# Kernel tuning notes

Measured on AMD Instinct MI355X. Metric: run time of the kernel, lower is better.

Reference implementation:

```python
"""One inference step of a hybrid autoregressive decoder (DEPTH layers) serving a prompt group and a sample group with the same weights.

Layer: adaLN-modulated RMSNorm -> single combined input projection whose columns are partitioned between a Mamba-2 SSD head group (8 heads) and a multi-head latent attention head group (8 heads) -> per-group transforms -> concat over head groups -> one output projection -> gated residual; adaLN-modulated RMSNorm -> squared-ReLU MLP -> gated residual. Final adaLN-modulated RMSNorm.

Inputs:
  x_prompt (BATCH, SEQ, D_MODEL), x_sample (DEC_BATCH, DEC_SEQ, D_MODEL)
  cache_kv_latent (DEPTH, N_PHYS, PAGE_SIZE, KV_RANK)  paged compressed KV latent (post RMSNorm)
  cache_k_rope    (DEPTH, N_PHYS, PAGE_SIZE, QK_ROPE)  paged decoupled rotary key (rotated)
  state_conv (DEPTH, DEC_BATCH, CONV_WIDTH-1, CONV_DIM) last pre-conv x/B/C rows
  state_ssm  (DEPTH, DEC_BATCH, SSD_HEADS, SSD_HEAD_DIM, SSD_STATE)
  page_table (DEC_BATCH, N_PAGES) int32, N_PAGES = PAST_LEN // PAGE_SIZE, N_PHYS = 5 * DEC_BATCH * N_PAGES // 4
  c_prompt (BATCH, D_MODEL), c_sample (DEC_BATCH, D_MODEL), then weights.
Returns the tuple:
  y_prompt (BATCH, SEQ, D_MODEL), y_sample (DEC_BATCH, DEC_SEQ, D_MODEL),
  kv_latent_prompt (DEPTH, BATCH, SEQ, KV_RANK), k_rope_prompt (DEPTH, BATCH, SEQ, QK_ROPE),
  conv_prompt (DEPTH, BATCH, CONV_WIDTH-1, CONV_DIM), ssm_prompt (DEPTH, BATCH, SSD_HEADS, SSD_HEAD_DIM, SSD_STATE),
  kv_latent_sample (DEPTH, DEC_BATCH, DEC_SEQ, KV_RANK), k_rope_sample (DEPTH, DEC_BATCH, DEC_SEQ, QK_ROPE),
  conv_sample (DEPTH, DEC_BATCH, CONV_WIDTH-1, CONV_DIM), ssm_sample (DEPTH, DEC_BATCH, SSD_HEADS, SSD_HEAD_DIM, SSD_STATE)
"""
import math
import jax
import jax.numpy as jnp
from jax import lax

D_MODEL = 1024
BATCH = 2
SEQ = 8192
DEPTH = 1
DEC_BATCH = 128
DEC_SEQ = 4
PAST_LEN = 8192
PAGE_SIZE = 128

SSD_HEADS = 8
SSD_HEAD_DIM = 64
SSD_INNER = SSD_HEADS * SSD_HEAD_DIM
SSD_GROUPS = 2
SSD_STATE = 128
CONV_WIDTH = 4
SSD_CHUNK = 128
CONV_DIM = SSD_INNER + 2 * SSD_GROUPS * SSD_STATE
MLA_HEADS = 8
QK_NOPE = 64
QK_ROPE = 32
V_DIM = 64
KV_RANK = 256
Q_RANK = 384
MLA_INNER = MLA_HEADS * V_DIM
ROPE_THETA = 10000.0
ATTN_SCALE = 1.0 / math.sqrt(QK_NOPE + QK_ROPE)
Q_BLOCK = 128
MIX_WIDTH = SSD_INNER + MLA_INNER
D_FF = 4 * D_MODEL
IN_PROJ_DIM = SSD_INNER + CONV_DIM + SSD_HEADS + Q_RANK + KV_RANK + QK_ROPE
EPS = 1e-6


def rmsnorm(x, g):
    xf = x.astype(jnp.float32)
    y = xf * lax.rsqrt(jnp.mean(xf * xf, axis=-1, keepdims=True) + EPS)
    return (y * g.astype(jnp.float32)).astype(x.dtype)


def modulate(x, g, shift, scale):
    return rmsnorm(x, g) * (1.0 + scale[:, None, :]) + shift[:, None, :]


def rope_tables(pos):
    inv = 1.0 / (ROPE_THETA ** (jnp.arange(0, QK_ROPE, 2, dtype=jnp.float32) / QK_ROPE))
    ang = pos.astype(jnp.float32)[:, None] * inv[None, :]
    return jnp.cos(ang), jnp.sin(ang)


def apply_rope(x, cos, sin):
    x1, x2 = jnp.split(x.astype(jnp.float32), 2, axis=-1)
    return jnp.concatenate([x1 * cos - x2 * sin, x1 * sin + x2 * cos], axis=-1).astype(x.dtype)


def causal_conv(xp, w, b):
    y = lax.conv_general_dilated(xp, w[:, None, :], window_strides=(1,), padding="VALID",
                                 dimension_numbers=("NWC", "WIO", "NWC"), feature_group_count=CONV_DIM)
    return y + b


def ssd_scan(xs, dt, a, bm, cm, h0, chunk):
    """Exact chunked SSD: h_t = exp(dt_t a) h_{t-1} + dt_t x_t B_t^T, y_t = h_t C_t.
    xs (b,L,H,P), dt (b,L,H), a (H), bm/cm (b,L,G,N), h0 (b,H,P,N)."""
    b, L, H, P = xs.shape
    nc = L // chunk
    rep = H // SSD_GROUPS
    f32 = jnp.float32
    xc = xs.astype(f32).reshape(b, nc, chunk, H, P)
    bc = jnp.repeat(bm.astype(f32), rep, axis=2).reshape(b, nc, chunk, H, SSD_STATE)
    cc = jnp.repeat(cm.astype(f32), rep, axis=2).reshape(b, nc, chunk, H, SSD_STATE)
    dtc = dt.reshape(b, nc, chunk, H)
    acs = jnp.cumsum(dtc * a, axis=2)
    seg = acs[:, :, :, None, :] - acs[:, :, None, :, :]
    causal = jnp.tril(jnp.ones((chunk, chunk), bool))[None, None, :, :, None]
    decay = jnp.exp(jnp.where(causal, seg, -jnp.inf))
    scores = jnp.einsum("bcihn,bcjhn->bcijh", cc, bc) * decay * dtc[:, :, None, :, :]
    y_diag = jnp.einsum("bcijh,bcjhp->bcihp", scores, xc)
    to_end = jnp.exp(acs[:, :, -1:, :] - acs) * dtc
    s_chunk = jnp.einsum("bcjhn,bcjhp->bchpn", bc, xc * to_end[..., None])
    chunk_decay = jnp.exp(acs[:, :, -1, :])

    def step(h, inp):
        dec, s = inp
        return dec[:, :, None, None] * h + s, h

    h_fin, h_prev = lax.scan(step, h0.astype(f32),
                             (jnp.moveaxis(chunk_decay, 1, 0), jnp.moveaxis(s_chunk, 1, 0)))
    h_prev = jnp.moveaxis(h_prev, 0, 1)
    y_off = jnp.einsum("bcihn,bchpn->bcihp", cc, h_prev) * jnp.exp(acs)[..., None]
    return (y_diag + y_off).reshape(b, L, H, P), h_fin


def ssd_mixer(z, xbc_pad, dt_raw, h0, lw):
    b, L, _ = z.shape
    xbc = jax.nn.silu(causal_conv(xbc_pad, lw["conv_w"], lw["conv_b"]))
    xs, bm, cm = jnp.split(xbc, [SSD_INNER, SSD_INNER + SSD_GROUPS * SSD_STATE], axis=-1)
    xs = xs.reshape(b, L, SSD_HEADS, SSD_HEAD_DIM)
    bm = bm.reshape(b, L, SSD_GROUPS, SSD_STATE)
    cm = cm.reshape(b, L, SSD_GROUPS, SSD_STATE)
    dt = jax.nn.softplus(dt_raw.astype(jnp.float32) + lw["dt_bias"].astype(jnp.float32))
    a = -jnp.exp(lw["a_log"].astype(jnp.float32))
    chunk = SSD_CHUNK if L % SSD_CHUNK == 0 else L
    y, h_fin = ssd_scan(xs, dt, a, bm, cm, h0, chunk)
    y = y + lw["d_skip"].astype(jnp.float32)[:, None] * xs.astype(jnp.float32)
    y = y.reshape(b, L, SSD_INNER) * jax.nn.silu(z.astype(jnp.float32))
    return rmsnorm(y, lw["norm_ssd_g"]).astype(z.dtype), h_fin.astype(z.dtype)


def mla_project(q_lat, kv_lat, kr_raw, pos, lw):
    b, L, _ = q_lat.shape
    q = (rmsnorm(q_lat, lw["q_norm_g"]) @ lw["w_uq"]).reshape(b, L, MLA_HEADS, QK_NOPE + QK_ROPE)
    q_nope, q_rope = jnp.split(q, [QK_NOPE], axis=-1)
    cos, sin = rope_tables(pos)
    q_rope = apply_rope(q_rope, cos[None, :, None, :], sin[None, :, None, :])
    kr = apply_rope(kr_raw, cos[None], sin[None])
    ckv = rmsnorm(kv_lat, lw["kv_norm_g"])
    q_abs = jnp.einsum("blhd,rhd->blhr", q_nope, lw["w_uk"])
    return q_abs, q_rope, ckv, kr


def mla_attend_prompt(q_abs, q_rope, ckv, kr):
    b, L = q_abs.shape[:2]
    nb = L // Q_BLOCK
    qa = jnp.moveaxis(q_abs.reshape(b, nb, Q_BLOCK, MLA_HEADS, KV_RANK), 1, 0)
    qr = jnp.moveaxis(q_rope.reshape(b, nb, Q_BLOCK, MLA_HEADS, QK_ROPE), 1, 0)
    kpos = jnp.arange(L, dtype=jnp.int32)

    def one_block(args):
        qa_b, qr_b, start = args
        s = jnp.einsum("bqhr,bkr->bhqk", qa_b, ckv) + jnp.einsum("bqhd,bkd->bhqk", qr_b, kr)
        qpos = start + jnp.arange(Q_BLOCK, dtype=jnp.int32)
        s = jnp.where(kpos[None, :] <= qpos[:, None], s.astype(jnp.float32) * ATTN_SCALE, -jnp.inf)
        p = jax.nn.softmax(s, axis=-1).astype(ckv.dtype)
        return jnp.einsum("bhqk,bkr->bqhr", p, ckv)

    o = lax.map(one_block, (qa, qr, jnp.arange(nb, dtype=jnp.int32) * Q_BLOCK))
    return jnp.moveaxis(o, 0, 1).reshape(b, L, MLA_HEADS, KV_RANK)


def mla_attend_sample(q_abs, q_rope, ckv, kr, ckv_past, kr_past):
    t = q_abs.shape[1]
    past = ckv_past.shape[1]
    s_past = jnp.einsum("bqhr,bkr->bhqk", q_abs, ckv_past) + jnp.einsum("bqhd,bkd->bhqk", q_rope, kr_past)
    s_new = jnp.einsum("bqhr,bkr->bhqk", q_abs, ckv) + jnp.einsum("bqhd,bkd->bhqk", q_rope, kr)
    causal = jnp.tril(jnp.ones((t, t), bool))
    s_new = jnp.where(causal, s_new.astype(jnp.float32) * ATTN_SCALE, -jnp.inf)
    s = jnp.concatenate([s_past.astype(jnp.float32) * ATTN_SCALE, s_new], axis=-1)
    p = jax.nn.softmax(s, axis=-1).astype(ckv.dtype)
    return (jnp.einsum("bhqk,bkr->bqhr", p[..., :past], ckv_past)
            + jnp.einsum("bhqk,bkr->bqhr", p[..., past:], ckv))


def mixer(h, pos, conv_prev, h0, ckv_past, kr_past, lw):
    b, L, _ = h.shape
    proj = h @ lw["w_in"]
    c1 = SSD_INNER
    c2 = c1 + CONV_DIM
    c3 = c2 + SSD_HEADS
    c4 = c3 + Q_RANK
    c5 = c4 + KV_RANK
    z, xbc, dt_raw, q_lat, kv_lat, kr_raw = jnp.split(proj, [c1, c2, c3, c4, c5], axis=-1)
    xbc_pad = jnp.concatenate([conv_prev.astype(xbc.dtype), xbc], axis=1)
    new_conv = xbc_pad[:, L:]
    y_ssd, h_fin = ssd_mixer(z, xbc_pad, dt_raw, h0, lw)
    q_abs, q_rope, ckv, kr = mla_project(q_lat, kv_lat, kr_raw, pos, lw)
    if ckv_past is None:
        o_lat = mla_attend_prompt(q_abs, q_rope, ckv, kr)
    else:
        o_lat = mla_attend_sample(q_abs, q_rope, ckv, kr, ckv_past, kr_past)
    o = jnp.einsum("blhr,rhd->blhd", o_lat, lw["w_uv"]).reshape(b, L, MLA_INNER)
    y_attn = rmsnorm(o, lw["norm_attn_g"])
    mix = jnp.concatenate([y_ssd, y_attn], axis=-1) @ lw["w_out"]
    return mix, ckv, kr, new_conv, h_fin


def layer_block(x, c, pos, conv_prev, h0, ckv_past, kr_past, lw):
    ada = jax.nn.silu(c) @ lw["w_ada"] + lw["b_ada"]
    sh1, sc1, g1, sh2, sc2, g2 = jnp.split(ada, 6, axis=-1)
    mix, ckv, kr, new_conv, h_fin = mixer(modulate(x, lw["norm_mix_g"], sh1, sc1), pos,
                                          conv_prev, h0, ckv_past, kr_past, lw)
    x = x + g1[:, None, :] * mix
    u = jax.nn.relu(modulate(x, lw["norm_mlp_g"], sh2, sc2) @ lw["w_up"])
    x = x + g2[:, None, :] * (jnp.square(u) @ lw["w_down"])
    return x, ckv, kr, new_conv, h_fin


def final_norm(x, c, w_ada_final, b_ada_final, norm_final_g):
    ada = jax.nn.silu(c) @ w_ada_final + b_ada_final
    shift, scale = jnp.split(ada, 2, axis=-1)
    return modulate(x, norm_final_g, shift, scale)


def setup_inputs(seed: int = 0) -> dict:
    key = jax.random.key(seed)
    ks = jax.random.split(key, 32)
    f32 = jnp.float32
    n_pages = PAST_LEN // PAGE_SIZE
    n_phys = (DEC_BATCH * n_pages * 5) // 4

    def nrm(k, shape, scale):
        return jax.random.normal(k, shape, f32) * scale

    def gain(k, n):
        return 1.0 + nrm(k, (DEPTH, n), 0.02)

    x_prompt = nrm(ks[0], (BATCH, SEQ, D_MODEL), 1.0)
    x_sample = nrm(ks[1], (DEC_BATCH, DEC_SEQ, D_MODEL), 1.0)
    cache_kv_latent = nrm(ks[2], (DEPTH, n_phys, PAGE_SIZE, KV_RANK), 1.0)
    cache_k_rope = nrm(ks[3], (DEPTH, n_phys, PAGE_SIZE, QK_ROPE), 1.0)
    state_conv = nrm(ks[4], (DEPTH, DEC_BATCH, CONV_WIDTH - 1, CONV_DIM), 1.0)
    state_ssm = nrm(ks[5], (DEPTH, DEC_BATCH, SSD_HEADS, SSD_HEAD_DIM, SSD_STATE), 0.5)
    page_table = jax.random.permutation(ks[6], n_phys)[: DEC_BATCH * n_pages].reshape(DEC_BATCH, n_pages).astype(jnp.int32)
    c_prompt = nrm(ks[7], (BATCH, D_MODEL), 1.0)
    c_sample = nrm(ks[8], (DEC_BATCH, D_MODEL), 1.0)
    w_ada = nrm(ks[9], (DEPTH, D_MODEL, 6 * D_MODEL), 0.5 * D_MODEL ** -0.5)
    b_ada = nrm(ks[10], (DEPTH, 6 * D_MODEL), 0.02)
    norm_mix_g = gain(ks[11], D_MODEL)
    w_in = nrm(ks[12], (DEPTH, D_MODEL, IN_PROJ_DIM), D_MODEL ** -0.5)
    conv_w = nrm(ks[13], (DEPTH, CONV_WIDTH, CONV_DIM), CONV_WIDTH ** -0.5)
    conv_b = nrm(ks[14], (DEPTH, CONV_DIM), 0.02)
    dt0 = jnp.exp(jax.random.uniform(ks[15], (DEPTH, SSD_HEADS), f32, math.log(1e-3), math.log(1e-1)))
    dt_bias = dt0 + jnp.log(-jnp.expm1(-dt0))
    a_log = jnp.log(jax.random.uniform(ks[16], (DEPTH, SSD_HEADS), f32, 1.0, 16.0))
    d_skip = gain(ks[17], SSD_HEADS)
    norm_ssd_g = gain(ks[18], SSD_INNER)
    q_norm_g = gain(ks[19], Q_RANK)
    kv_norm_g = gain(ks[20], KV_RANK)
    w_uq = nrm(ks[21], (DEPTH, Q_RANK, MLA_HEADS * (QK_NOPE + QK_ROPE)), Q_RANK ** -0.5)
    w_uk = nrm(ks[22], (DEPTH, KV_RANK, MLA_HEADS, QK_NOPE), KV_RANK ** -0.5)
    w_uv = nrm(ks[23], (DEPTH, KV_RANK, MLA_HEADS, V_DIM), KV_RANK ** -0.5)
    norm_attn_g = gain(ks[24], MLA_INNER)
    w_out = nrm(ks[25], (DEPTH, MIX_WIDTH, D_MODEL), MIX_WIDTH ** -0.5)
    norm_mlp_g = gain(ks[26], D_MODEL)
    w_up = nrm(ks[27], (DEPTH, D_MODEL, D_FF), D_MODEL ** -0.5)
    w_down = nrm(ks[28], (DEPTH, D_FF, D_MODEL), D_FF ** -0.5)
    w_ada_final = nrm(ks[29], (D_MODEL, 2 * D_MODEL), 0.5 * D_MODEL ** -0.5)
    b_ada_final = nrm(ks[30], (2 * D_MODEL,), 0.02)
    norm_final_g = 1.0 + nrm(ks[31], (D_MODEL,), 0.02)
    return {"x_prompt": x_prompt, "x_sample": x_sample,
            "cache_kv_latent": cache_kv_latent, "cache_k_rope": cache_k_rope,
            "state_conv": state_conv, "state_ssm": state_ssm, "page_table": page_table,
            "c_prompt": c_prompt, "c_sample": c_sample,
            "w_ada": w_ada, "b_ada": b_ada, "norm_mix_g": norm_mix_g, "w_in": w_in,
            "conv_w": conv_w, "conv_b": conv_b, "dt_bias": dt_bias, "a_log": a_log,
            "d_skip": d_skip, "norm_ssd_g": norm_ssd_g, "q_norm_g": q_norm_g,
            "kv_norm_g": kv_norm_g, "w_uq": w_uq, "w_uk": w_uk, "w_uv": w_uv,
            "norm_attn_g": norm_attn_g, "w_out": w_out, "norm_mlp_g": norm_mlp_g,
            "w_up": w_up, "w_down": w_down, "w_ada_final": w_ada_final,
            "b_ada_final": b_ada_final, "norm_final_g": norm_final_g}


def reference(x_prompt, x_sample, cache_kv_latent, cache_k_rope, state_conv, state_ssm, page_table,
              c_prompt, c_sample, w_ada, b_ada, norm_mix_g, w_in, conv_w, conv_b, dt_bias, a_log,
              d_skip, norm_ssd_g, q_norm_g, kv_norm_g, w_uq, w_uk, w_uv, norm_attn_g, w_out,
              norm_mlp_g, w_up, w_down, w_ada_final, b_ada_final, norm_final_g):
    b_p, seq = x_prompt.shape[0], x_prompt.shape[1]
    n_seq = page_table.shape[0]
    past_len = page_table.shape[1] * PAGE_SIZE
    pos_p = jnp.arange(seq, dtype=jnp.int32)
    pos_s = past_len + jnp.arange(x_sample.shape[1], dtype=jnp.int32)
    xp, xs = x_prompt, x_sample
    kvp, krp, cvp, ssp = [], [], [], []
    kvs, krs, cvs, sss = [], [], [], []
    for l in range(DEPTH):
        lw = {"w_ada": w_ada[l], "b_ada": b_ada[l], "norm_mix_g": norm_mix_g[l], "w_in": w_in[l],
              "conv_w": conv_w[l], "conv_b": conv_b[l], "dt_bias": dt_bias[l], "a_log": a_log[l],
              "d_skip": d_skip[l], "norm_ssd_g": norm_ssd_g[l], "q_norm_g": q_norm_g[l],
              "kv_norm_g": kv_norm_g[l], "w_uq": w_uq[l], "w_uk": w_uk[l], "w_uv": w_uv[l],
              "norm_attn_g": norm_attn_g[l], "w_out": w_out[l], "norm_mlp_g": norm_mlp_g[l],
              "w_up": w_up[l], "w_down": w_down[l]}
        conv0 = jnp.zeros((b_p, CONV_WIDTH - 1, CONV_DIM), x_prompt.dtype)
        h0 = jnp.zeros((b_p, SSD_HEADS, SSD_HEAD_DIM, SSD_STATE), jnp.float32)
        xp, ckv, kr, cv, hs = layer_block(xp, c_prompt, pos_p, conv0, h0, None, None, lw)
        kvp.append(ckv)
        krp.append(kr)
        cvp.append(cv)
        ssp.append(hs)
        ckv_past = cache_kv_latent[l, page_table].reshape(n_seq, past_len, KV_RANK)
        kr_past = cache_k_rope[l, page_table].reshape(n_seq, past_len, QK_ROPE)
        xs, ckv, kr, cv, hs = layer_block(xs, c_sample, pos_s, state_conv[l], state_ssm[l],
                                          ckv_past, kr_past, lw)
        kvs.append(ckv)
        krs.append(kr)
        cvs.append(cv)
        sss.append(hs)
    y_prompt = final_norm(xp, c_prompt, w_ada_final, b_ada_final, norm_final_g)
    y_sample = final_norm(xs, c_sample, w_ada_final, b_ada_final, norm_final_g)
    return (y_prompt, y_sample, jnp.stack(kvp), jnp.stack(krp), jnp.stack(cvp), jnp.stack(ssp),
            jnp.stack(kvs), jnp.stack(krs), jnp.stack(cvs), jnp.stack(sss))
```

## Files before the change

kernel.hip:

```cpp
#include <hip/hip_runtime.h>
#include <cstdio>
#include <cstdint>

#ifndef MK_PER_PHASE
#define MK_PER_PHASE 0
#endif
namespace pg8 {
#define PG8_LAS __attribute__((address_space(3)))
typedef unsigned short bf16_t;
typedef short bf16x8 __attribute__((ext_vector_type(8)));
typedef float f32x4 __attribute__((ext_vector_type(4)));
typedef unsigned u32x4 __attribute__((ext_vector_type(4)));
constexpr int BM = 256, BK = 64, HALF = 128, HTB = HALF * BK * 2  , STAGE_BYTES = 8 * HTB, NXCD = 8, WGM = 8;

__host__ __device__ __forceinline__ int lds_byte(int r, int c) { const int st = (r >> 4) * 2 + (c >> 5), rr = r & 15, cc = c & 31, ob = rr * 64 + cc * 2; return st * 1024 + (ob ^ (((ob >> 9) & 1) << 5)); }
__host__ __device__ __forceinline__ void stage_rc(int b, int& R, int& C) { const int st = b / 1024, sb = b % 1024, swz = sb ^ (((sb >> 9) & 1) << 5); R = (st >> 1) * 16 + swz / 64; C = (st & 1) * 32 + (swz % 64) / 2; }
__host__ __device__ __forceinline__ int perm32(int rho) { const int n = rho >> 4, i = rho & 15; return 8 * (i >> 2) + 4 * n + (i & 3); }

struct Unit { int pm, pn; };
struct Gemm { const bf16_t* A; const bf16_t* Bt; int M, N, K; };

struct StaticOrder {
    int nM, nN, nwg, G, c;
    __host__ __device__ void init(int M, int N, int G_, int c_) { nM = M / BM; nN = N / BM; nwg = nM * nN; G = G_; c = c_; }
    __host__ __device__ bool next(int i, Unit& u) const {
        const long L = (long)i * G + c; if (L >= nwg) return false;
        int wgid = (int)L; { const int q = nwg / NXCD, r = nwg % NXCD, xcd = wgid % NXCD, off = wgid / NXCD; wgid = (xcd < r ? xcd * (q + 1) : r * (q + 1) + (xcd - r) * q) + off; }
        const int nig = WGM * nN, gid = wgid / nig, fm = gid * WGM, gsz = (nM - fm) < WGM ? (nM - fm) : WGM;
        u.pm = fm + ((wgid % nig) % gsz); u.pn = (wgid % nig) / gsz; return true;
    }
    __device__ __forceinline__ void a_ready(const Unit&) const {}
    __device__ __forceinline__ void done(const Unit&) const {}
};

__device__ __forceinline__ unsigned cvt_pk_bf16(float lo, float hi) { unsigned r; asm volatile("v_cvt_pk_bf16_f32 %0, %1, %2" : "=v"(r) : "v"(lo), "v"(hi)); return r; }
typedef float f32x2 __attribute__((ext_vector_type(2)));
typedef unsigned u32x2 __attribute__((ext_vector_type(2)));
struct EpiProj {
    static constexpr bool PERM = true, AFTER_DRAIN = false;
    bf16_t* O; float* dtraw;
    __device__ __forceinline__ void operator()(const f32x4 (&acc)[2][2][4][2], const Unit& u, int wr, int wc, int fr, int fq) const {
        const int row0 = u.pm * BM + wr * 64 + fr, col0 = u.pn * BM + wc * 32 + 8 * fq;
#pragma unroll
        for (int ai = 0; ai < 2; ++ai)
#pragma unroll
            for (int m = 0; m < 4; ++m) { const int row = row0 + ai * HALF + m * 16; bf16_t* rowp = O + (size_t)row * 2304 + col0;
#pragma unroll
                for (int bj = 0; bj < 2; ++bj) { const f32x4 v0 = acc[ai][bj][m][0], v1 = acc[ai][bj][m][1];
                    u32x4 w; w.x = cvt_pk_bf16(v0[0], v0[1]); w.y = cvt_pk_bf16(v0[2], v0[3]); w.z = cvt_pk_bf16(v1[0], v1[1]); w.w = cvt_pk_bf16(v1[2], v1[3]);
                    *(u32x4*)(rowp + bj * HALF) = w;
                    if (col0 + bj * HALF == 2208) { *(f32x4*)(dtraw + (size_t)row * 8) = v0; *(f32x4*)(dtraw + (size_t)row * 8 + 4) = v1; } } }
    }
};
struct EpiQ {
    static constexpr bool PERM = false, AFTER_DRAIN = false;
    bf16_t* QP; bf16_t* QSN; bf16_t* QSR; const float* CS; float scl;
    __device__ __forceinline__ void operator()(const f32x4 (&acc)[2][2][4][2], const Unit& u, int wr, int wc, int fr, int fq) const {
        const int row0 = u.pm * BM + wr * 64 + fr;
#pragma unroll
        for (int ai = 0; ai < 2; ++ai)
#pragma unroll
            for (int m = 0; m < 4; ++m) { const int row = row0 + ai * HALF + m * 16; const bool isp = row < 16384; const int b = row >> 13, t = row & 8191, rs = row - 16384, l = rs & 3;
                if (u.pn < 2) {
#pragma unroll
                    for (int bj = 0; bj < 2; ++bj)
#pragma unroll
                        for (int n = 0; n < 2; ++n) { const int col = u.pn * BM + bj * HALF + wc * 32 + n * 16 + 4 * fq, h = col >> 6, d = col & 63; const f32x4 v = acc[ai][bj][m][n];
                            if (isp) { u32x2 w; w.x = cvt_pk_bf16(v[0] * scl, v[1] * scl); w.y = cvt_pk_bf16(v[2] * scl, v[3] * scl); *(u32x2*)(QP + ((size_t)(b * 8 + h) * 8192 + t) * 96 + d) = w; }
                            else { u32x2 w; w.x = cvt_pk_bf16(v[0], v[1]); w.y = cvt_pk_bf16(v[2], v[3]); *(u32x2*)(QSN + (size_t)rs * 512 + col) = w; } }
                } else {
                    const int pos = isp ? t : 8192 + l; const int i0 = 4 * fq;
                    const f32x4 c0 = *(const f32x4*)(CS + ((size_t)pos * 16 + i0) * 2), c1 = *(const f32x4*)(CS + ((size_t)pos * 16 + i0) * 2 + 4);
                    const float cs_[4] = {c0[0], c0[2], c1[0], c1[2]}, sn_[4] = {c0[1], c0[3], c1[1], c1[3]};
#pragma unroll
                    for (int bj = 0; bj < 2; ++bj) { const int h = 4 * bj + wc; const f32x4 x1 = acc[ai][bj][m][0], x2 = acc[ai][bj][m][1]; float o1[4], o2[4];
#pragma unroll
                        for (int j = 0; j < 4; ++j) { o1[j] = (x1[j] * cs_[j] - x2[j] * sn_[j]) * scl; o2[j] = (x1[j] * sn_[j] + x2[j] * cs_[j]) * scl; }
                        u32x2 w1, w2; w1.x = cvt_pk_bf16(o1[0], o1[1]); w1.y = cvt_pk_bf16(o1[2], o1[3]); w2.x = cvt_pk_bf16(o2[0], o2[1]); w2.y = cvt_pk_bf16(o2[2], o2[3]);
                        bf16_t* dst = isp ? QP + ((size_t)(b * 8 + h) * 8192 + t) * 96 + 64 + i0 : QSR + ((size_t)rs * 8 + h) * 32 + i0;
                        *(u32x2*)dst = w1; *(u32x2*)(dst + 16) = w2; }
                } }
    }
};
struct EpiKV {
    static constexpr bool PERM = true, AFTER_DRAIN = false;
    bf16_t* KP; bf16_t* VP;
    __device__ __forceinline__ void operator()(const f32x4 (&acc)[2][2][4][2], const Unit& u, int wr, int wc, int fr, int fq) const {
        const int row0 = u.pm * BM + wr * 64 + fr, col0 = u.pn * BM + wc * 32 + 8 * fq;
#pragma unroll
        for (int ai = 0; ai < 2; ++ai)
#pragma unroll
            for (int m = 0; m < 4; ++m) { const int row = row0 + ai * HALF + m * 16; const int b = row >> 13, t = row & 8191, tile = t >> 6, key = t & 63;
#pragma unroll
                for (int bj = 0; bj < 2; ++bj) { const int col = col0 + bj * HALF; const f32x4 v0 = acc[ai][bj][m][0], v1 = acc[ai][bj][m][1];
                    u32x4 w; w.x = cvt_pk_bf16(v0[0], v0[1]); w.y = cvt_pk_bf16(v0[2], v0[3]); w.z = cvt_pk_bf16(v1[0], v1[1]); w.w = cvt_pk_bf16(v1[2], v1[3]);
                    bf16_t* dst;
                    if (col < 512) { const int h = col >> 6, d = col & 63; dst = KP + ((((size_t)(b * 8 + h)) * 128 + tile) * 12 + (d >> 3)) * 512 + key * 8; }
                    else { const int cc = col - 512, h = cc >> 6, d = cc & 63; dst = VP + ((((size_t)(b * 8 + h)) * 128 + tile) * 2 + (d >> 5)) * 2048 + (key >> 4) * 512 + (key & 15) * 32 + (d & 31); }
                    *(u32x4*)dst = w; } }
    }
};
struct EpiRes {
    static constexpr bool PERM = false, AFTER_DRAIN = false;
    const float* baseP; const float* baseS; float* out; const float* ada; int goff;
    __device__ __forceinline__ void operator()(const f32x4 (&acc)[2][2][4][2], const Unit& u, int wr, int wc, int fr, int fq) const {
        const int row0 = u.pm * BM + wr * 64 + fr;
#pragma unroll
        for (int ai = 0; ai < 2; ++ai)
#pragma unroll
            for (int m = 0; m < 4; ++m) { const int row = row0 + ai * HALF + m * 16; const bool isp = row < 16384;
                const float* brow = isp ? baseP + (size_t)row * 1024 : baseS + (size_t)(row - 16384) * 1024;
                const float* g = ada + (size_t)(isp ? (row >> 13) : 2 + ((row - 16384) >> 2)) * 6144 + goff;
#pragma unroll
                for (int bj = 0; bj < 2; ++bj)
#pragma unroll
                    for (int n = 0; n < 2; ++n) { const int col = u.pn * BM + bj * HALF + wc * 32 + n * 16 + 4 * fq;
                        const f32x4 o = *(const f32x4*)(brow + col) + *(const f32x4*)(g + col) * acc[ai][bj][m][n];
                        *(f32x4*)(out + (size_t)row * 1024 + col) = o; } }
    }
};
struct EpiUp {
    static constexpr bool PERM = true, AFTER_DRAIN = false;
    bf16_t* O;
    __device__ __forceinline__ void operator()(const f32x4 (&acc)[2][2][4][2], const Unit& u, int wr, int wc, int fr, int fq) const {
        const int row0 = u.pm * BM + wr * 64 + fr, col0 = u.pn * BM + wc * 32 + 8 * fq;
#pragma unroll
        for (int ai = 0; ai < 2; ++ai)
#pragma unroll
            for (int m = 0; m < 4; ++m) { bf16_t* rowp = O + (size_t)(row0 + ai * HALF + m * 16) * 4096 + col0;
#pragma unroll
                for (int bj = 0; bj < 2; ++bj) { f32x4 v0 = acc[ai][bj][m][0], v1 = acc[ai][bj][m][1];
#pragma unroll
                    for (int j = 0; j < 4; ++j) { const float a = v0[j] > 0.f ? v0[j] : 0.f, b = v1[j] > 0.f ? v1[j] : 0.f; v0[j] = a * a; v1[j] = b * b; }
                    u32x4 w; w.x = cvt_pk_bf16(v0[0], v0[1]); w.y = cvt_pk_bf16(v0[2], v0[3]); w.z = cvt_pk_bf16(v1[0], v1[1]); w.w = cvt_pk_bf16(v1[2], v1[3]);
                    *(u32x4*)(rowp + bj * HALF) = w; } }
    }
};
template <class Epi, class Sched, bool ALIGN_EPI = false, bool SP2 = false>
__device__ __forceinline__ void gemm_phase(PG8_LAS unsigned char* lds, const Gemm g, const Sched& S, const Epi& E) {
    const int tid = threadIdx.x, wid = __builtin_amdgcn_readfirstlane(tid >> 6), lane = tid & 63, wr = wid >> 2, wc = wid & 3, fr = lane & 15, fq = lane >> 4;
    const int K = g.K, nt = K / BK;
    unsigned voffA[2], voffB[2];
#pragma unroll
    for (int i = 0; i < 2; ++i) { int R, C; stage_rc(tid * 16 + i * 8192, R, C); const int Rb = Epi::PERM ? ((R & ~31) + perm32(R & 31)) : R;
        voffA[i] = (unsigned)(R * K + C) * 2u; voffB[i] = (unsigned)(Rb * K + C) * 2u; }
    const size_t kstep = (size_t)(BK * 2);
    const size_t hstep = (size_t)HALF * K * 2;
    const size_t tstep = 2 * hstep;
    const unsigned ldsw = (unsigned)wid * 1024u;
    const int aoff = lds_byte(wr * 64 + fr, fq * 8), boff = lds_byte(wc * 32 + fr, fq * 8);
#define PG8_SA(b, h) (((b) * 2 + (h)) * HTB)
#define PG8_SB(b, h) ((4 + (b) * 2 + (h)) * HTB)
#define PG8_STAGE(bufoff, gbase, voff) do { _Pragma("unroll") for (int _i = 0; _i < 2; ++_i) \
        __builtin_amdgcn_global_load_lds((const unsigned*)((const char*)(gbase) + (voff)[_i]), (PG8_LAS unsigned*)(lds + (bufoff) + ldsw + _i * 8192), 16, 0, 0); } while (0)
#define PG8_LDA(dst, b, h) do { _Pragma("unroll") for (int m = 0; m < 4; ++m) _Pragma("unroll") for (int k = 0; k < 2; ++k) dst[m][k] = *(const PG8_LAS bf16x8*)(lds + PG8_SA(b, h) + aoff + m * 2048 + k * 1024); } while (0)
#define PG8_LDB(dst, b, h) do { _Pragma("unroll") for (int n = 0; n < 2; ++n) _Pragma("unroll") for (int k = 0; k < 2; ++k) dst[n][k] = *(const PG8_LAS bf16x8*)(lds + PG8_SB(b, h) + boff + n * 2048 + k * 1024); } while (0)
#define PG8_MMA(ai, bj, At, Bt) do { __builtin_amdgcn_s_setprio(1); _Pragma("unroll") for (int m = 0; m < 4; ++m) _Pragma("unroll") for (int n = 0; n < 2; ++n) _Pragma("unroll") for (int k = 0; k < 2; ++k) \
        acc[ai][bj][m][n] = __builtin_amdgcn_mfma_f32_16x16x32_bf16(Bt[n][k], At[m][k], acc[ai][bj][m][n], 0, 0, 0); __builtin_amdgcn_s_setprio(0); } while (0)
#define PG8_WAIT_V(n) asm volatile("s_waitcnt vmcnt(" #n ")" ::: "memory")
#define PG8_WAIT_L(n) asm volatile("s_waitcnt lgkmcnt(" #n ")" ::: "memory")
#define PG8_BAR __builtin_amdgcn_s_barrier()
#define PG8_SCHED __builtin_amdgcn_sched_barrier(0)
    Unit cur, nxt; int ui = 0;
    if (!S.next(0, cur)) return;
    f32x4 acc[2][2][4][2];
#pragma unroll
    for (int a = 0; a < 2; ++a)
#pragma unroll
        for (int b = 0; b < 2; ++b)
#pragma unroll
            for (int m = 0; m < 4; ++m)
#pragma unroll
                for (int n = 0; n < 2; ++n) acc[a][b][m][n] = (f32x4){0.f, 0.f, 0.f, 0.f};
    bf16x8 At[4][2], B0[2][2], B1[2][2];
    const char* cA = (const char*)g.A + (size_t)cur.pm * tstep; const char* cB = (const char*)g.Bt + (size_t)cur.pn * tstep;
    S.a_ready(cur);
    if constexpr (SP2) {
        PG8_STAGE(PG8_SB(0, 0), cB, voffB); PG8_STAGE(PG8_SB(0, 1), cB + hstep, voffB); PG8_STAGE(PG8_SA(0, 0), cA, voffA); PG8_STAGE(PG8_SA(0, 1), cA + hstep, voffA);
        if (wr == 1) PG8_BAR;
        PG8_WAIT_V(2); PG8_BAR;
        PG8_STAGE(PG8_SB(1, 0), cB + kstep, voffB); PG8_STAGE(PG8_SA(1, 0), cA + kstep, voffA); PG8_STAGE(PG8_SB(1, 1), cB + hstep + kstep, voffB);
        PG8_WAIT_V(6); PG8_BAR;
    } else {
        PG8_STAGE(PG8_SB(0, 0), cB, voffB); PG8_STAGE(PG8_SA(0, 0), cA, voffA); PG8_STAGE(PG8_SB(0, 1), cB + hstep, voffB); PG8_STAGE(PG8_SA(0, 1), cA + hstep, voffA);
        if (wr == 1) PG8_BAR;
        PG8_WAIT_V(4); PG8_BAR;
        PG8_STAGE(PG8_SB(1, 0), cB + kstep, voffB); PG8_STAGE(PG8_SA(1, 0), cA + kstep, voffA); PG8_STAGE(PG8_SB(1, 1), cB + hstep + kstep, voffB);
        PG8_WAIT_V(6); PG8_BAR;
    }
    for (;;) {
        const bool has_next = S.next(ui + 1, nxt);
        const char* nA = has_next ? (const char*)g.A + (size_t)nxt.pm * tstep : cA; const char* nB = has_next ? (const char*)g.Bt + (size_t)nxt.pn * tstep : cB;
        for (int t = 0; t < nt; t += 2) {
            const bool last = (t == nt - 2);
            const char* a1 = cA + (size_t)(t + 1) * kstep;
            const char* a2 = last ? nA : cA + (size_t)(t + 2) * kstep; const char* b2 = last ? nB : cB + (size_t)(t + 2) * kstep;
            const char* a3 = a2 + kstep; const char* b3 = b2 + kstep;
            if (last && has_next) S.a_ready(nxt);
            if constexpr (SP2) {
            PG8_LDB(B0, 0, 0); PG8_LDB(B1, 0, 1); PG8_SCHED; PG8_LDA(At, 0, 0); PG8_STAGE(PG8_SA(1, 1), a1 + hstep, voffA);
            PG8_WAIT_V(8); PG8_WAIT_L(0); PG8_BAR; PG8_MMA(0, 0, At, B0); PG8_MMA(0, 1, At, B1); PG8_BAR; PG8_SCHED;
            PG8_LDA(At, 0, 1); PG8_STAGE(PG8_SB(0, 0), b2, voffB); PG8_STAGE(PG8_SB(0, 1), b2 + hstep, voffB); PG8_STAGE(PG8_SA(0, 0), a2, voffA);
            PG8_WAIT_V(8); PG8_WAIT_L(0); PG8_BAR; PG8_MMA(1, 0, At, B0); PG8_MMA(1, 1, At, B1); PG8_BAR; PG8_SCHED;
            PG8_LDB(B0, 1, 0); PG8_LDB(B1, 1, 1); PG8_SCHED; PG8_LDA(At, 1, 0); PG8_STAGE(PG8_SA(0, 1), a2 + hstep, voffA);
            PG8_WAIT_V(8); PG8_WAIT_L(0); PG8_BAR; PG8_MMA(0, 0, At, B0); PG8_MMA(0, 1, At, B1); PG8_BAR; PG8_SCHED;
            PG8_LDA(At, 1, 1); PG8_STAGE(PG8_SB(1, 0), b3, voffB); PG8_STAGE(PG8_SB(1, 1), b3 + hstep, voffB); PG8_STAGE(PG8_SA(1, 0), a3, voffA);
            PG8_WAIT_V(8); PG8_WAIT_L(0); PG8_BAR; PG8_MMA(1, 0, At, B0); PG8_MMA(1, 1, At, B1); PG8_BAR; PG8_SCHED;
            } else {
            PG8_LDB(B0, 0, 0); PG8_SCHED; PG8_LDA(At, 0, 0); PG8_STAGE(PG8_SA(1, 1), a1 + hstep, voffA);
            PG8_WAIT_L(8); PG8_BAR; PG8_WAIT_L(0); PG8_MMA(0, 0, At, B0); PG8_BAR; PG8_SCHED;
            PG8_LDB(B1, 0, 1); PG8_STAGE(PG8_SB(0, 0), b2, voffB);
            PG8_BAR; PG8_WAIT_L(0); PG8_MMA(0, 1, At, B1); PG8_BAR;
            PG8_LDA(At, 0, 1); PG8_STAGE(PG8_SA(0, 0), a2, voffA);
            PG8_BAR; PG8_WAIT_L(0); PG8_MMA(1, 0, At, B0); PG8_BAR; PG8_SCHED;
            PG8_STAGE(PG8_SB(0, 1), b2 + hstep, voffB);
            PG8_WAIT_V(6); PG8_BAR; PG8_MMA(1, 1, At, B1); PG8_BAR;
            PG8_LDB(B0, 1, 0); PG8_SCHED; PG8_LDA(At, 1, 0); PG8_STAGE(PG8_SA(0, 1), a2 + hstep, voffA);
            PG8_WAIT_L(8); PG8_BAR; PG8_WAIT_L(0); PG8_MMA(0, 0, At, B0); PG8_BAR; PG8_SCHED;
            PG8_LDB(B1, 1, 1); PG8_STAGE(PG8_SB(1, 0), b3, voffB);
            PG8_BAR; PG8_WAIT_L(0); PG8_MMA(0, 1, At, B1); PG8_BAR;
            PG8_LDA(At, 1, 1); PG8_STAGE(PG8_SA(1, 0), a3, voffA);
            PG8_BAR; PG8_WAIT_L(0); PG8_MMA(1, 0, At, B0); PG8_BAR; PG8_SCHED;
            PG8_STAGE(PG8_SB(1, 1), b3 + hstep, voffB);
            PG8_WAIT_V(6); PG8_BAR; PG8_MMA(1, 1, At, B1); PG8_BAR;
            }
        }
        if constexpr (ALIGN_EPI) { if (wr == 0) PG8_BAR; }
        if constexpr (!Epi::AFTER_DRAIN) { E(acc, cur, wr, wc, fr, fq); S.done(cur); }
        if (!has_next) break;
#pragma unroll
        for (int a = 0; a < 2; ++a)
#pragma unroll
            for (int b = 0; b < 2; ++b)
#pragma unroll
                for (int m = 0; m < 4; ++m)
#pragma unroll
                    for (int n = 0; n < 2; ++n) acc[a][b][m][n] = (f32x4){0.f, 0.f, 0.f, 0.f};
        cur = nxt; cA = nA; cB = nB; ++ui;
        if constexpr (ALIGN_EPI) { if (wr == 1) PG8_BAR; }
    }
    PG8_WAIT_V(0);
    if constexpr (!ALIGN_EPI) { if (wr == 0) PG8_BAR; }
    PG8_BAR;
    if constexpr (Epi::AFTER_DRAIN) { E.fused(acc, cur, wr, wc, fr, fq, lds, wid, lane); S.done(cur); }
#undef PG8_SA
#undef PG8_SB
#undef PG8_STAGE
#undef PG8_LDA
#undef PG8_LDB
#undef PG8_MMA
#undef PG8_WAIT_V
#undef PG8_WAIT_L
#undef PG8_BAR
#undef PG8_SCHED
}
}
constexpr int DM = 1024, SEQ = 8192, MP = 16384, NSEQ = 128, MS = 512, MT = 16896, NPROJ = 2304, DFF = 4096;
constexpr float EPS = 1e-6f;
constexpr float SCL2 = 0.1472444460259031f;
constexpr size_t MiB = 1u << 20;
constexpr size_t WS_CTL = 0, CTL_ZERO_BYTES = 1 * MiB;
constexpr size_t WS_WIN = 2 * MiB, WS_WUQ = 7 * MiB, WS_WKV = 8 * MiB, WS_WOUT = 9 * MiB, WS_WUP = 11 * MiB, WS_WDOWN = 19 * MiB;
constexpr size_t WS_ADA = 27 * MiB, WS_ADAF = 31 * MiB, WS_CS = 33 * MiB, WS_DTRAW = 35 * MiB, WS_DT = 36 * MiB, WS_QSN = 37 * MiB, WS_QSR = 38 * MiB, WS_KRS = 38 * MiB + 512 * 1024;
constexpr size_t WS_OPART = 39 * MiB, WS_ML = 47 * MiB, WS_H1 = 48 * MiB, WS_PROJ = 82 * MiB, WS_XBC = 158 * MiB, WS_QN = 192 * MiB, WS_CKV = 206 * MiB;
constexpr size_t WS_QP = 216 * MiB, WS_KP = 240 * MiB, WS_VP = 264 * MiB, WS_YSSD = 280 * MiB, WS_OATT = 314 * MiB, WS_AMIX = 332 * MiB, WS_X1 = 366 * MiB, WS_U = 432 * MiB, WS_X2 = 564 * MiB, WS_SCH = 632 * MiB, WS_HP = 664 * MiB, WS_CD = 680 * MiB, WS_EACS = 681 * MiB, WS_END = 682 * MiB;
constexpr int CW_BAR = 4096;
constexpr size_t O_YP = 0, O_YS = 16777216, O_KVP = 17301504, O_KRP = 21495808, O_CVP = 22020096, O_SSP = 22026240, O_KVS = 22157312, O_KRS = 22288384, O_CVS = 22304768, O_SSS = 22697984, O_END = 31086592;
constexpr int PHASE_LDS = 143360, LDSCTL_OFF = PHASE_LDS, MISC_OFF = LDSCTL_OFF + 320, LDS_BYTES = 147456;
constexpr int NWAVES = 8, NPHASE = 13;

#define GAS __attribute__((address_space(1)))
#define LAS __attribute__((address_space(3)))
typedef unsigned short bf16;
typedef unsigned v4u __attribute__((ext_vector_type(4)));
typedef unsigned v2u __attribute__((ext_vector_type(2)));
typedef float f32x4 __attribute__((ext_vector_type(4)));
typedef float f32x16 __attribute__((ext_vector_type(16)));
typedef short bf16x8 __attribute__((ext_vector_type(8)));
typedef short s16x4 __attribute__((ext_vector_type(4)));
#define LDS_WAIT() asm volatile("s_waitcnt lgkmcnt(0)" ::: "memory")
__device__ __forceinline__ unsigned f2bf(float f) { unsigned u = __builtin_bit_cast(unsigned, f); return (u + 0x7fffu + ((u >> 16) & 1u)) >> 16; }
__device__ __forceinline__ unsigned pk2(float lo, float hi) { return f2bf(lo) | (f2bf(hi) << 16); }
__device__ __forceinline__ float bflo(unsigned w) { return __uint_as_float(w << 16); }
__device__ __forceinline__ float bfhi(unsigned w) { return __uint_as_float(w & 0xffff0000u); }
__device__ __forceinline__ float bf2f(bf16 v) { return __uint_as_float((unsigned)v << 16); }
__device__ __forceinline__ float wave_sum(float v) {
#pragma unroll
    for (int o = 1; o < 64; o <<= 1) v += __shfl_xor(v, o);
    return v;
}
__device__ __forceinline__ float siluf(float v) { return v / (1.f + __expf(-v)); }

__constant__ double ROPE_REV[16] = {0.15915494309189535, 0.08949940160889101, 0.050329212104487035, 0.0283021958306234, 0.015915494309189534, 0.008949940160889102, 0.005032921210448704, 0.00283021958306234,
    0.0015915494309189536, 0.0008949940160889102, 0.0005032921210448703, 0.00028302195830623395, 0.00015915494309189535, 8.949940160889102e-05, 5.0329212104487035e-05, 2.8302195830623396e-05};

#define XB_TMO      128
#define XB_XCNT(j)  (256  + 64 * (j))
#define XB_XSUB(j)  (1280 + 64 * (j))
#define XB_XGEN(j)  (2304 + 64 * (j))
#define XB_TOP      3328
#define XB_TOPGEN   3392
#define XCD_BAR_WORDS 3456
#define XB_SPIN_CAP (1u << 18)

__device__ __forceinline__ unsigned xb_ld(unsigned* p)              { return __hip_atomic_load(p, __ATOMIC_RELAXED, __HIP_MEMORY_SCOPE_AGENT); }
__device__ __forceinline__ unsigned xb_add(unsigned* p, unsigned v) { return __hip_atomic_fetch_add(p, v, __ATOMIC_RELAXED, __HIP_MEMORY_SCOPE_AGENT); }
__device__ __forceinline__ unsigned xb_xcc_id() { return (unsigned)__builtin_amdgcn_s_getreg((3 << 11) | 20) & 0xFu; }
#define XB_SPIN(cond, bar) do { unsigned _sp = 0; while (cond) { __builtin_amdgcn_s_sleep(1); \
    if ((++_sp & 255u) == 0u) { if (xb_ld(&(bar)[XB_TMO])) break; if (_sp > XB_SPIN_CAP) { atomicAdd(&(bar)[XB_TMO], 1u); break; } } } } while (0)

struct XcdBarrier {
    unsigned* bar; unsigned x;
    volatile LAS unsigned* st;
};

__device__ __forceinline__ XcdBarrier xcd_barrier_post(unsigned* bar, volatile LAS unsigned* st) {
    XcdBarrier b; b.bar = bar; b.x = xb_xcc_id(); b.st = st;
    if (threadIdx.x == 0) (void)xb_add(&bar[XB_XCNT(b.x)], 1u);
    return b;
}
__device__ __forceinline__ void xcd_barrier_complete(unsigned* bar, unsigned x, unsigned& nloc, unsigned& nx) {
    const unsigned G = gridDim.x * gridDim.y * gridDim.z;
    unsigned sum, cnt, mine, sp = 0u;
    for (;;) {
        sum = 0u; cnt = 0u; mine = 0u;
#pragma unroll
        for (unsigned j = 0; j < 16; ++j) { const unsigned c = xb_ld(&bar[XB_XCNT(j)]); sum += c; cnt += (c > 0u) ? 1u : 0u; mine = (j == x) ? c : mine; }
        if (sum == G) break;
        __builtin_amdgcn_s_sleep(1);
        if ((++sp & 255u) == 0u) { if (xb_ld(&bar[XB_TMO])) break; if (sp > XB_SPIN_CAP) { atomicAdd(&bar[XB_TMO], 1u); break; } }
    }
    nloc = mine > 0u ? mine : 1u; nx = cnt > 0u ? cnt : 1u;
}

__device__ __forceinline__ void xcd_barrier(const XcdBarrier& b) {
    asm volatile("s_waitcnt vmcnt(0)" ::: "memory");
    __syncthreads();
    if (threadIdx.x == 0) {
        unsigned* bar = b.bar;
        __builtin_amdgcn_s_waitcnt(0);
        unsigned nloc = b.st[0], nx = b.st[1];
        if (nloc == 0u) { xcd_barrier_complete(bar, b.x, nloc, nx); b.st[0] = nloc; b.st[1] = nx; }
        const unsigned old = xb_add(&bar[XB_XSUB(b.x)], 1u);
        const unsigned gen = old / nloc;
        if (old + 1u == (gen + 1u) * nloc) {
            __builtin_amdgcn_fence(__ATOMIC_RELEASE, "agent");
            asm volatile("s_waitcnt vmcnt(0)" ::: "memory");
            const unsigned og = xb_add(&bar[XB_TOP], 1u);
            const unsigned tg = og / nx;
            if (og + 1u == (tg + 1u) * nx) xb_add(&bar[XB_TOPGEN], 1u);
            else XB_SPIN(xb_ld(&bar[XB_TOPGEN]) == tg, bar);
            __builtin_amdgcn_fence(__ATOMIC_ACQUIRE, "agent");
            xb_add(&bar[XB_XGEN(b.x)], 1u);
            asm volatile("s_waitcnt vmcnt(0)" ::: "memory");
        } else {
            XB_SPIN(xb_ld(&bar[XB_XGEN(b.x)]) == gen, bar);
            __builtin_amdgcn_fence(__ATOMIC_ACQUIRE, "agent");
            asm volatile("s_waitcnt vmcnt(0)" ::: "memory");
        }
    }
    __syncthreads();
}

struct Args { const void* in[32]; float* out; unsigned char* ws; int ph_lo, ph_hi; };
struct Frame {
    LAS unsigned char* lds;
    volatile LAS unsigned* MISC;
    unsigned* ctl;
    int wave, vcu, G;
    const Args* ap;
    float* out; unsigned char* ws;
    __device__ __forceinline__ const void* inp(int k) const { asm volatile("" : "+s"(k)); return ap->in[k]; }
    __device__ __forceinline__ const float* xp() const { return (const float*)inp(0); }
    __device__ __forceinline__ const float* xs() const { return (const float*)inp(1); }
    __device__ __forceinline__ const float* cache_kv() const { return (const float*)inp(2); }
    __device__ __forceinline__ const float* cache_kr() const { return (const float*)inp(3); }
    __device__ __forceinline__ const float* sconv() const { return (const float*)inp(4); }
    __device__ __forceinline__ const float* sssm() const { return (const float*)inp(5); }
    __device__ __forceinline__ const int* ptab() const { return (const int*)inp(6); }
    __device__ __forceinline__ const float* cprm() const { return (const float*)inp(7); }
    __device__ __forceinline__ const float* csmp() const { return (const float*)inp(8); }
    __device__ __forceinline__ const float* w_ada() const { return (const float*)inp(9); }
    __device__ __forceinline__ const float* b_ada() const { return (const float*)inp(10); }
    __device__ __forceinline__ const float* g_mix() const { return (const float*)inp(11); }
    __device__ __forceinline__ const float* w_in() const { return (const float*)inp(12); }
    __device__ __forceinline__ const float* conv_w() const { return (const float*)inp(13); }
    __device__ __forceinline__ const float* conv_b() const { return (const float*)inp(14); }
    __device__ __forceinline__ const float* dt_bias() const { return (const float*)inp(15); }
    __device__ __forceinline__ const float* a_log() const { return (const float*)inp(16); }
    __device__ __forceinline__ const float* d_skip() const { return (const float*)inp(17); }
    __device__ __forceinline__ const float* g_ssd() const { return (const float*)inp(18); }
    __device__ __forceinline__ const float* g_q() const { return (const float*)inp(19); }
    __device__ __forceinline__ const float* g_kv() const { return (const float*)inp(20); }
    __device__ __forceinline__ const float* w_uq() const { return (const float*)inp(21); }
    __device__ __forceinline__ const float* w_uk() const { return (const float*)inp(22); }
    __device__ __forceinline__ const float* w_uv() const { return (const float*)inp(23); }
    __device__ __forceinline__ const float* g_attn() const { return (const float*)inp(24); }
    __device__ __forceinline__ const float* w_out() const { return (const float*)inp(25); }
    __device__ __forceinline__ const float* g_mlp() const { return (const float*)inp(26); }
    __device__ __forceinline__ const float* w_up() const { return (const float*)inp(27); }
    __device__ __forceinline__ const float* w_down() const { return (const float*)inp(28); }
    __device__ __forceinline__ const float* w_adaf() const { return (const float*)inp(29); }
    __device__ __forceinline__ const float* b_adaf() const { return (const float*)inp(30); }
    __device__ __forceinline__ const float* g_fin() const { return (const float*)inp(31); }
};
#define WSP(T, off) ((T*)(F.ws + (off)))

__device__ __forceinline__ int tid_fresh() { int t = threadIdx.x; asm volatile("" : "+v"(t)); return t; }
__device__ __forceinline__ int crow(int r, int hi) { return (r & 3) + 8 * (r >> 2) + 4 * hi; }
template <int MODE> __device__ __forceinline__ int srccol(int n) {
    if (MODE == 1) { if (n < 1536) return n; if (n < 2208) return n + 8; if (n < 2216) return n - 2208 + 1536; return -1; }
    if (MODE == 2) { return n < 512 ? (n >> 6) * 96 + (n & 63) : ((n - 512) >> 5) * 96 + 64 + ((n - 512) & 31); }
    return n;
}
template <int MODE> __device__ __forceinline__ void transpose_item(const float* W, int K, int Nsrc, bf16* WT, int nblk, LAS float* scr, int item, int lane) {
    const int kb = item / nblk, nb = item % nblk, k0 = 64 * kb, n0 = 32 * nb;
    const int sc = srccol<MODE>(n0 + (lane & 31));
#pragma unroll 8
    for (int i = 0; i < 32; ++i) { const int kk = 2 * i + (lane >> 5); scr[kk * 33 + (lane & 31)] = sc >= 0 ? W[(size_t)(k0 + kk) * Nsrc + sc] : 0.f; }
    LDS_WAIT(); asm volatile("" ::: "memory");
    const int c = lane & 7;
#pragma unroll
    for (int j = 0; j < 4; ++j) { const int n = (lane >> 3) + 8 * j; const LAS float* s = scr + (8 * c) * 33 + n;
        v4u o; o.x = pk2(s[0 * 33], s[1 * 33]); o.y = pk2(s[2 * 33], s[3 * 33]); o.z = pk2(s[4 * 33], s[5 * 33]); o.w = pk2(s[6 * 33], s[7 * 33]);
        *(v4u*)(WT + (size_t)(n0 + n) * K + k0 + 8 * c) = o; }
    LDS_WAIT(); asm volatile("" ::: "memory");
}

__device__ __forceinline__ void p0_prologue(Frame& F) {
    const int tid = tid_fresh(), lane = tid & 63;
    const int gw = F.vcu * NWAVES + F.wave, NGW = F.G * NWAVES;
    {
        constexpr int KST = 2064;
        if (tid == 0) *(LAS unsigned*)(F.lds + 139264) = 0u;
        __syncthreads();
        for (int slab = F.vcu; slab < 256; slab += F.G) {
            const int n0 = slab * 32; const bool fin = n0 >= 6144; const float* W = fin ? F.w_adaf() : F.w_ada(); const int Nw = fin ? 2048 : 6144; const int nb = fin ? n0 - 6144 : n0;
            __syncthreads();
            { const int c = tid & 31, kp = tid >> 5;
#pragma unroll 8
              for (int p = 0; p < 32; ++p) { const int k = 2 * (p * 16 + kp); const float w0 = W[(size_t)k * Nw + nb + c], w1 = W[(size_t)(k + 1) * Nw + nb + c]; *(LAS unsigned*)(F.lds + c * KST + k * 2) = pk2(w0, w1); } }
            __syncthreads();
            if (F.wave < 5) {
                const int r32 = lane & 31, hi = lane >> 5, m = 32 * F.wave + r32;
                const float* cp = m < 2 ? F.cprm() + m * 1024 : F.csmp() + (size_t)(m < 130 ? m - 2 : 0) * 1024; const bool valid = m < 130;
                f32x16 acc = {};
#pragma unroll 4
                for (int d0 = 0; d0 < 64; ++d0) {
                    const f32x4 a0 = *(const f32x4*)(cp + 16 * d0 + 8 * hi), a1 = *(const f32x4*)(cp + 16 * d0 + 8 * hi + 4);
                    v4u w; w.x = pk2(siluf(a0[0]), siluf(a0[1])); w.y = pk2(siluf(a0[2]), siluf(a0[3])); w.z = pk2(siluf(a1[0]), siluf(a1[1])); w.w = pk2(siluf(a1[2]), siluf(a1[3]));
                    if (!valid) w = (v4u){0u, 0u, 0u, 0u};
                    const bf16x8 bq = *(const LAS bf16x8*)(F.lds + r32 * KST + (16 * d0 + 8 * hi) * 2);
                    acc = __builtin_amdgcn_mfma_f32_32x32x16_bf16(__builtin_bit_cast(bf16x8, w), bq, acc, 0, 0, 0);
                }
                const float bias = fin ? F.b_adaf()[nb + r32] : F.b_ada()[nb + r32];
                float* O = fin ? WSP(float, WS_ADAF) : WSP(float, WS_ADA); const int No = fin ? 2048 : 6144;
#pragma unroll
                for (int r = 0; r < 16; ++r) { const int mm = 32 * F.wave + crow(r, hi); if (mm < 130) O[(size_t)mm * No + nb + r32] = acc[r] + bias; }
            }
        }
    }
    {
        LAS float* scr = (LAS float*)(F.lds + 67584 + F.wave * 8448);
        constexpr int I_IN = 16 * 72, I_UQ = 6 * 24, I_KV = 4 * 32, I_OUT = 16 * 32, I_UP = 16 * 128, I_DN = 64 * 32;
        constexpr int NITEMS = I_IN + I_UQ + I_KV + I_OUT + I_UP + I_DN;
        LAS unsigned* ctr = (LAS unsigned*)(F.lds + 139264);
        for (;;) {
            unsigned k_ = 0; if (lane == 0) k_ = __hip_atomic_fetch_add(ctr, 1u, __ATOMIC_RELAXED, __HIP_MEMORY_SCOPE_WORKGROUP); k_ = (unsigned)__builtin_amdgcn_readfirstlane((int)k_);
            const int it = F.vcu + (int)k_ * F.G; if (it >= NITEMS) break;
            int r = it;
            if (r < I_IN) { transpose_item<1>(F.w_in(), 1024, 2216, WSP(bf16, WS_WIN), 72, scr, r, lane); continue; } r -= I_IN;
            if (r < I_UQ) { transpose_item<2>(F.w_uq(), 384, 768, WSP(bf16, WS_WUQ), 24, scr, r, lane); continue; } r -= I_UQ;
            if (r < I_KV) { const int nb = r % 32, kb = r / 32;
                if (nb < 16) transpose_item<0>(F.w_uk(), 256, 512, WSP(bf16, WS_WKV), 16, scr, kb * 16 + nb, lane);
                else transpose_item<0>(F.w_uv(), 256, 512, WSP(bf16, WS_WKV) + 512 * 256, 16, scr, kb * 16 + (nb - 16), lane);
                continue; } r -= I_KV;
            if (r < I_OUT) { transpose_item<0>(F.w_out(), 1024, 1024, WSP(bf16, WS_WOUT), 32, scr, r, lane); continue; } r -= I_OUT;
            if (r < I_UP) { transpose_item<0>(F.w_up(), 1024, 4096, WSP(bf16, WS_WUP), 128, scr, r, lane); continue; } r -= I_UP;
            transpose_item<0>(F.w_down(), 4096, 1024, WSP(bf16, WS_WDOWN), 32, scr, r, lane);
        }
    }
    for (int idx = (F.vcu * 512 + tid); idx < 8196 * 16; idx += F.G * 512) {
        const int pos = idx >> 4, i = idx & 15; double rev = (double)pos * ROPE_REV[i]; rev -= __builtin_rint(rev); const float fr = (float)rev;
        WSP(float, WS_CS)[2 * idx] = __builtin_amdgcn_cosf(fr); WSP(float, WS_CS)[2 * idx + 1] = __builtin_amdgcn_sinf(fr);
    }
}

__device__ __forceinline__ const float* xrow_of(Frame& F, int m) { return m < MP ? F.xp() + (size_t)m * DM : F.xs() + (size_t)(m - MP) * DM; }
__device__ __forceinline__ int arow_of(int m) { return m < MP ? (m >> 13) : 2 + ((m - MP) >> 2); }

template <bool BF16OUT> __device__ __forceinline__ void norm_mod_row(const float* xr_, const float* g, const float* sc, const float* sh, void* orow, int lane) {
    const f32x4* xr = (const f32x4*)xr_ + lane;
    f32x4 v[4]; float s2 = 0.f;
#pragma unroll
    for (int j = 0; j < 4; ++j) { v[j] = xr[64 * j]; s2 += (v[j][0] * v[j][0] + v[j][1] * v[j][1]) + (v[j][2] * v[j][2] + v[j][3] * v[j][3]); }
    const float rstd = 1.f / sqrtf(wave_sum(s2) * (1.f / 1024.f) + EPS);
#pragma unroll
    for (int j = 0; j < 4; ++j) { const f32x4 gg = ((const f32x4*)g)[lane + 64 * j], cc = ((const f32x4*)sc)[lane + 64 * j], hh = ((const f32x4*)sh)[lane + 64 * j];
        f32x4 o;
#pragma unroll
        for (int e = 0; e < 4; ++e) o[e] = v[j][e] * rstd * gg[e] * (1.f + cc[e]) + hh[e];
        if (BF16OUT) { v2u w; w.x = pk2(o[0], o[1]); w.y = pk2(o[2], o[3]); ((v2u*)orow)[lane + 64 * j] = w; }
        else ((f32x4*)orow)[lane + 64 * j] = o; }
}

template <bool BF16OUT, class RowFn> __device__ __forceinline__ void norm_mod_rows4(const RowFn& rf, const float* g, int m0, int stride, int lane) {
    f32x4 v[4][4]; float s2[4];
#pragma unroll
    for (int i = 0; i < 4; ++i) { const f32x4* xr = (const f32x4*)rf.x(m0 + i * stride) + lane;
#pragma unroll
        for (int j = 0; j < 4; ++j) v[i][j] = xr[64 * j]; }
#pragma unroll
    for (int i = 0; i < 4; ++i) { float a = 0.f;
#pragma unroll
        for (int j = 0; j < 4; ++j) a += (v[i][j][0] * v[i][j][0] + v[i][j][1] * v[i][j][1]) + (v[i][j][2] * v[i][j][2] + v[i][j][3] * v[i][j][3]);
        s2[i] = a; }
#pragma unroll
    for (int o = 1; o < 64; o <<= 1) {
#pragma unroll
        for (int i = 0; i < 4; ++i) s2[i] += __shfl_xor(s2[i], o); }
#pragma unroll
    for (int i = 0; i < 4; ++i) { const int m = m0 + i * stride; const float rstd = 1.f / sqrtf(s2[i] * (1.f / 1024.f) + EPS); const float* sc = rf.sc(m); const float* sh = rf.sh(m); void* orow = rf.o(m);
#pragma unroll
        for (int j = 0; j < 4; ++j) { const f32x4 gg = ((const f32x4*)g)[lane + 64 * j], cc = ((const f32x4*)sc)[lane + 64 * j], hh = ((const f32x4*)sh)[lane + 64 * j];
            f32x4 o;
#pragma unroll
            for (int e = 0; e < 4; ++e) o[e] = v[i][j][e] * rstd * gg[e] * (1.f + cc[e]) + hh[e];
            if (BF16OUT) { v2u w; w.x = pk2(o[0], o[1]); w.y = pk2(o[2], o[3]); ((v2u*)orow)[lane + 64 * j] = w; }
            else ((f32x4*)orow)[lane + 64 * j] = o; } }
}

__device__ __forceinline__ void p3_row(Frame& F, int row, const int lane) {
    const bf16* PROJ = WSP(bf16, WS_PROJ); const bf16* P = PROJ + (size_t)row * NPROJ;
    const bool isp = row < MP; const int b = row >> 13, rs = row - MP, s = rs >> 2, l = rs & 3; const int t = isp ? (row & 8191) : l;
#pragma unroll
    for (int half = 0; half < 2; ++half) {
        const int c0 = half * 512 + 8 * lane;
        float acc[8], cur[8];
        { const f32x4 b0 = *(const f32x4*)(F.conv_b() + c0), b1 = *(const f32x4*)(F.conv_b() + c0 + 4);
#pragma unroll
          for (int e = 0; e < 4; ++e) { acc[e] = b0[e]; acc[4 + e] = b1[e]; } }
#pragma unroll
        for (int j = 0; j < 4; ++j) {
            const int tt = t - 3 + j; float xin[8];
            if (tt >= 0) { const v4u w = *(const v4u*)(PROJ + (size_t)(row - 3 + j) * NPROJ + 512 + c0);
                xin[0] = bflo(w.x); xin[1] = bfhi(w.x); xin[2] = bflo(w.y); xin[3] = bfhi(w.y); xin[4] = bflo(w.z); xin[5] = bfhi(w.z); xin[6] = bflo(w.w); xin[7] = bfhi(w.w); }
            else if (!isp) { const float* sp = F.sconv() + ((size_t)s * 3 + (3 + tt)) * 1024 + c0; const f32x4 a0 = *(const f32x4*)sp, a1 = *(const f32x4*)(sp + 4);
#pragma unroll
                for (int e = 0; e < 4; ++e) { xin[e] = a0[e]; xin[4 + e] = a1[e]; } }
            else {
#pragma unroll
                for (int e = 0; e < 8; ++e) xin[e] = 0.f; }
            const f32x4 w0 = *(const f32x4*)(F.conv_w() + j * 1024 + c0), w1 = *(const f32x4*)(F.conv_w() + j * 1024 + c0 + 4);
#pragma unroll
            for (int e = 0; e < 4; ++e) { acc[e] += w0[e] * xin[e]; acc[4 + e] += w1[e] * xin[4 + e]; }
            if (j == 3) {
#pragma unroll
                for (int e = 0; e < 8; ++e) cur[e] = xin[e]; }
        }
        v4u o; o.x = pk2(siluf(acc[0]), siluf(acc[1])); o.y = pk2(siluf(acc[2]), siluf(acc[3])); o.z = pk2(siluf(acc[4]), siluf(acc[5])); o.w = pk2(siluf(acc[6]), siluf(acc[7]));
        *(v4u*)(WSP(bf16, WS_XBC) + (size_t)row * 1024 + c0) = o;
        float* cdst = nullptr;
        if (isp) { if (t >= SEQ - 3) cdst = F.out + O_CVP + ((size_t)b * 3 + (t - (SEQ - 3))) * 1024 + c0; }
        else { if (l >= 1) cdst = F.out + O_CVS + ((size_t)s * 3 + (l - 1)) * 1024 + c0; }
        if (cdst) { *(f32x4*)cdst = (f32x4){cur[0], cur[1], cur[2], cur[3]}; *(f32x4*)(cdst + 4) = (f32x4){cur[4], cur[5], cur[6], cur[7]}; }
    }
    if (lane < 8) { const float x = WSP(float, WS_DTRAW)[(size_t)row * 8 + lane] + F.dt_bias()[lane]; WSP(float, WS_DT)[(size_t)row * 8 + lane] = x > 20.f ? x : log1pf(__expf(x)); }
    {
        float v[6]; float s2 = 0.f;
#pragma unroll
        for (int j = 0; j < 3; ++j) { const unsigned w = *(const unsigned*)(P + 1536 + 2 * lane + 128 * j); v[2 * j] = bflo(w); v[2 * j + 1] = bfhi(w); s2 += v[2 * j] * v[2 * j] + v[2 * j + 1] * v[2 * j + 1]; }
        const float rstd = 1.f / sqrtf(wave_sum(s2) * (1.f / 384.f) + EPS);
#pragma unroll
        for (int j = 0; j < 3; ++j) { const int c = 2 * lane + 128 * j; *(unsigned*)(WSP(bf16, WS_QN) + (size_t)row * 384 + c) = pk2(v[2 * j] * rstd * F.g_q()[c], v[2 * j + 1] * rstd * F.g_q()[c + 1]); }
    }
    {
        const v2u w = *(const v2u*)(P + 1920 + 4 * lane); float v[4] = {bflo(w.x), bfhi(w.x), bflo(w.y), bfhi(w.y)};
        const float s2 = (v[0] * v[0] + v[1] * v[1]) + (v[2] * v[2] + v[3] * v[3]);
        const float rstd = 1.f / sqrtf(wave_sum(s2) * (1.f / 256.f) + EPS);
        const f32x4 g = *(const f32x4*)(F.g_kv() + 4 * lane); f32x4 o;
#pragma unroll
        for (int e = 0; e < 4; ++e) o[e] = v[e] * rstd * g[e];
        float* od = isp ? F.out + O_KVP + (size_t)row * 256 + 4 * lane : F.out + O_KVS + (size_t)rs * 256 + 4 * lane;
        *(f32x4*)od = o;
        v2u q; q.x = pk2(o[0], o[1]); q.y = pk2(o[2], o[3]); *(v2u*)(WSP(bf16, WS_CKV) + (size_t)row * 256 + 4 * lane) = q;
    }
    if (lane < 32) {
        const int i = lane & 15; const float x1 = bf2f(P[2176 + i]), x2 = bf2f(P[2176 + 16 + i]);
        const int pos = isp ? t : SEQ + l; const float c = WSP(float, WS_CS)[((size_t)pos * 16 + i) * 2], sn = WSP(float, WS_CS)[((size_t)pos * 16 + i) * 2 + 1];
        const float val = lane < 16 ? x1 * c - x2 * sn : x1 * sn + x2 * c;
        if (isp) { F.out[O_KRP + (size_t)row * 32 + lane] = val; const bf16 vb = (bf16)f2bf(val);
#pragma unroll
            for (int h = 0; h < 8; ++h) WSP(bf16, WS_KP)[((((size_t)(b * 8 + h)) * 128 + (t >> 6)) * 12 + 8 + (lane >> 3)) * 512 + (t & 63) * 8 + (lane & 7)] = vb; }
        else { F.out[O_KRS + (size_t)rs * 32 + lane] = val; WSP(bf16, WS_KRS)[(size_t)rs * 32 + lane] = (bf16)f2bf(val); }
    }
}

__device__ __forceinline__ void ssd_sample_unit(Frame& F, int u) {
    const int tid = tid_fresh(); const int s = u >> 3, h = u & 7, g = h >> 2, p = tid >> 3, nq = tid & 7;
    const float a = -__expf(F.a_log()[h]);
    const bf16* XBC = WSP(bf16, WS_XBC); const float* DT = WSP(float, WS_DT); float* Y = WSP(float, WS_YSSD);
    const size_t so = ((size_t)(s * 8 + h) * 64 + p) * 128 + 16 * nq;
    float st[16];
#pragma unroll
    for (int j = 0; j < 4; ++j) { const f32x4 v = *(const f32x4*)(F.sssm() + so + 4 * j); st[4 * j] = v[0]; st[4 * j + 1] = v[1]; st[4 * j + 2] = v[2]; st[4 * j + 3] = v[3]; }
#pragma unroll
    for (int t = 0; t < 4; ++t) {
        const size_t row = (size_t)MP + s * 4 + t; const float dtv = DT[row * 8 + h], xv = bf2f(XBC[row * 1024 + h * 64 + p]);
        const v4u b0 = *(const v4u*)(XBC + row * 1024 + 512 + g * 128 + 16 * nq), b1 = *(const v4u*)(XBC + row * 1024 + 512 + g * 128 + 16 * nq + 8);
        const v4u c0 = *(const v4u*)(XBC + row * 1024 + 768 + g * 128 + 16 * nq), c1 = *(const v4u*)(XBC + row * 1024 + 768 + g * 128 + 16 * nq + 8);
        const unsigned bw[8] = {b0.x, b0.y, b0.z, b0.w, b1.x, b1.y, b1.z, b1.w}, cw[8] = {c0.x, c0.y, c0.z, c0.w, c1.x, c1.y, c1.z, c1.w};
        const float dA = __expf(dtv * a), dx = dtv * xv; float part = 0.f;
#pragma unroll
        for (int j = 0; j < 8; ++j) { st[2 * j] = st[2 * j] * dA + dx * bflo(bw[j]); st[2 * j + 1] = st[2 * j + 1] * dA + dx * bfhi(bw[j]); part += st[2 * j] * bflo(cw[j]) + st[2 * j + 1] * bfhi(cw[j]); }
        part += __shfl_xor(part, 1); part += __shfl_xor(part, 2); part += __shfl_xor(part, 4);
        if (nq == 0) Y[row * 512 + h * 64 + p] = part;
    }
#pragma unroll
    for (int j = 0; j < 4; ++j) *(f32x4*)(F.out + O_SSS + so + 4 * j) = (f32x4){st[4 * j], st[4 * j + 1], st[4 * j + 2], st[4 * j + 3]};
}

__device__ __forceinline__ unsigned cvtpk_s(float lo, float hi) { typedef float f2 __attribute__((ext_vector_type(2))); typedef __bf16 b2 __attribute__((ext_vector_type(2))); f2 v = {lo, hi}; b2 b = __builtin_convertvector(v, b2); return __builtin_bit_cast(unsigned, b); }
__device__ __forceinline__ float rowmax32(const f32x16& p0, const f32x16& p1) {
    float a = __builtin_fmaxf(__builtin_fmaxf(p0[0], p0[1]), p1[0]), b = __builtin_fmaxf(__builtin_fmaxf(p0[2], p0[3]), p1[1]); a = __builtin_fmaxf(__builtin_fmaxf(a, p1[2]), p1[3]);
#pragma unroll
    for (int r = 4; r < 16; r += 4) { a = __builtin_fmaxf(__builtin_fmaxf(a, p0[r]), p0[r + 1]); b = __builtin_fmaxf(__builtin_fmaxf(b, p0[r + 2]), p0[r + 3]); a = __builtin_fmaxf(__builtin_fmaxf(a, p1[r]), p1[r + 1]); b = __builtin_fmaxf(__builtin_fmaxf(b, p1[r + 2]), p1[r + 3]); }
    a = __builtin_fmaxf(a, b);
    { auto rr = __builtin_amdgcn_permlane32_swap(__float_as_uint(a), __float_as_uint(a), false, false); return fmaxf(__uint_as_float(rr[0]), __uint_as_float(rr[1])); }
}
__device__ __forceinline__ void pv_block(f32x16& o, unsigned vb, bf16x8 pa0, bf16x8 pa1, bf16x8 pa2, bf16x8 pa3) {
    s16x4 lo[4], hi[4];
#pragma unroll
    for (int ks = 0; ks < 4; ++ks) {
        asm volatile("ds_read_b64_tr_b16 %0,%1 offset:%c2" : "=&v"(lo[ks]) : "v"(vb), "i"(ks * 1024) : "memory");
        asm volatile("ds_read_b64_tr_b16 %0,%1 offset:%c2" : "=&v"(hi[ks]) : "v"(vb), "i"(ks * 1024 + 512) : "memory"); }
    asm volatile("s_waitcnt lgkmcnt(0)" ::: "memory"); __builtin_amdgcn_sched_barrier(0);
#define PKV(k) (bf16x8){lo[k][0], lo[k][1], lo[k][2], lo[k][3], hi[k][0], hi[k][1], hi[k][2], hi[k][3]}
    o = __builtin_amdgcn_mfma_f32_32x32x16_bf16(pa0, PKV(0), o, 0, 0, 0);
    o = __builtin_amdgcn_mfma_f32_32x32x16_bf16(pa1, PKV(1), o, 0, 0, 0);
    o = __builtin_amdgcn_mfma_f32_32x32x16_bf16(pa2, PKV(2), o, 0, 0, 0);
    o = __builtin_amdgcn_mfma_f32_32x32x16_bf16(pa3, PKV(3), o, 0, 0, 0);
#undef PKV
}
__device__ __forceinline__ void softmax_step(f32x16& p0, f32x16& p1, float& m, float& l, float& alpha, bf16x8& pa0, bf16x8& pa1, bf16x8& pa2, bf16x8& pa3) {
    const float rm = rowmax32(p0, p1); const float mn = fmaxf(m, rm);
    alpha = __builtin_amdgcn_exp2f(m - mn); m = mn;
    typedef float f32x2_ __attribute__((ext_vector_type(2)));
    const f32x2_ mn2 = {mn, mn}; f32x2_ acc2 = {0.f, 0.f};
#pragma unroll
    for (int r = 0; r < 16; r += 2) { f32x2_ d0 = (f32x2_){p0[r], p0[r + 1]} - mn2, d1 = (f32x2_){p1[r], p1[r + 1]} - mn2;
        d0.x = __builtin_amdgcn_exp2f(d0.x); d0.y = __builtin_amdgcn_exp2f(d0.y); d1.x = __builtin_amdgcn_exp2f(d1.x); d1.y = __builtin_amdgcn_exp2f(d1.y);
        acc2 += d0; acc2 += d1; p0[r] = d0.x; p0[r + 1] = d0.y; p1[r] = d1.x; p1[r + 1] = d1.y; }
    l = l * alpha + (acc2.x + acc2.y);
    v4u w0, w1, w2, w3;
    w0.x = cvtpk_s(p0[0], p0[1]); w0.y = cvtpk_s(p0[2], p0[3]); w0.z = cvtpk_s(p0[4], p0[5]); w0.w = cvtpk_s(p0[6], p0[7]);
    w1.x = cvtpk_s(p0[8], p0[9]); w1.y = cvtpk_s(p0[10], p0[11]); w1.z = cvtpk_s(p0[12], p0[13]); w1.w = cvtpk_s(p0[14], p0[15]);
    w2.x = cvtpk_s(p1[0], p1[1]); w2.y = cvtpk_s(p1[2], p1[3]); w2.z = cvtpk_s(p1[4], p1[5]); w2.w = cvtpk_s(p1[6], p1[7]);
    w3.x = cvtpk_s(p1[8], p1[9]); w3.y = cvtpk_s(p1[10], p1[11]); w3.z = cvtpk_s(p1[12], p1[13]); w3.w = cvtpk_s(p1[14], p1[15]);
    pa0 = __builtin_bit_cast(bf16x8, w0); pa1 = __builtin_bit_cast(bf16x8, w1); pa2 = __builtin_bit_cast(bf16x8, w2); pa3 = __builtin_bit_cast(bf16x8, w3);
}

constexpr int AP_K = 0, AP_V = 24576, AP_WS = 40960;
__device__ __forceinline__ void attn_prompt_unit(Frame& F, int bh, int qb) {
    const int tid = tid_fresh(), lane = tid & 63, wid = F.wave, r32 = lane & 31, hi = lane >> 5;
    const int b = bh >> 3, h = bh & 7, q0 = qb * 256, NT = 4 * (qb + 1), qrel = wid * 32 + r32;
    const bf16* Qw = WSP(bf16, WS_QP) + ((size_t)bh * SEQ + q0 + wid * 32 + r32) * 96 + hi * 8;
    bf16x8 qr[6];
#pragma unroll
    for (int d0 = 0; d0 < 6; ++d0) qr[d0] = *(const bf16x8*)(Qw + d0 * 16);
    const v4u* Kg = (const v4u*)(WSP(bf16, WS_KP) + (size_t)bh * 128 * 6144);
    const v4u* Vg = (const v4u*)(WSP(bf16, WS_VP) + (size_t)bh * 128 * 4096);
    LAS unsigned char* L = F.lds;
    LAS float* wsf = (LAS float*)(L + AP_WS) + wid * 64;
    const unsigned vb0 = (unsigned)(size_t)(L + AP_V) + ((lane >> 4) & 1) * 32 + (lane & 3) * 8 + (4 * hi + ((lane & 15) >> 2)) * 64;
    v4u k0r = Kg[tid], k1r = (tid < 256) ? Kg[512 + tid] : (v4u){0u, 0u, 0u, 0u}, v0r = Vg[tid];
    float m = -1e30f, l = 0.f; f32x16 o0 = {}, o1 = {};
    for (int t = 0; t < NT; ++t) {
        const int buf = t & 1;
        LAS v4u* Kb = (LAS v4u*)(L + AP_K + buf * 12288); LAS v4u* Vb = (LAS v4u*)(L + AP_V + buf * 8192);
        Kb[tid] = k0r; if (tid < 256) Kb[512 + tid] = k1r; Vb[tid] = v0r;
        __syncthreads();
        if (t + 1 < NT) { k0r = Kg[(size_t)(t + 1) * 768 + tid]; if (tid < 256) k1r = Kg[(size_t)(t + 1) * 768 + 512 + tid]; v0r = Vg[(size_t)(t + 1) * 512 + tid]; }
        const int jb = t - (NT - 4);
        if (jb >= 0 && wid * 32 + 31 < 64 * jb) continue;
        const LAS unsigned char* kp = L + AP_K + buf * 12288 + hi * 1024 + r32 * 16;
        f32x16 p0 = {}, p1 = {};
#pragma unroll
        for (int d0 = 0; d0 < 6; ++d0) { const bf16x8 a0 = *(const LAS bf16x8*)(kp + d0 * 2048), a1 = *(const LAS bf16x8*)(kp + d0 * 2048 + 512);
            p0 = __builtin_amdgcn_mfma_f32_32x32x16_bf16(a0, qr[d0], p0, 0, 0, 0); p1 = __builtin_amdgcn_mfma_f32_32x32x16_bf16(a1, qr[d0], p1, 0, 0, 0); }
        if (jb >= 0) {
#pragma unroll
            for (int r = 0; r < 16; ++r) { const int kv = 64 * jb + crow(r, hi); if (kv > qrel) p0[r] = -INFINITY; if (kv + 32 > qrel) p1[r] = -INFINITY; } }
        float alpha; bf16x8 pa0, pa1, pa2, pa3;
        softmax_step(p0, p1, m, l, alpha, pa0, pa1, pa2, pa3);
        if (hi == 0) wsf[r32] = alpha;
        LDS_WAIT();
#pragma unroll
        for (int r = 0; r < 16; ++r) { const float f = wsf[crow(r, hi)]; o0[r] *= f; o1[r] *= f; }
        LDS_WAIT();
        const unsigned vb = vb0 + buf * 8192;
        pv_block(o0, vb, pa0, pa1, pa2, pa3);
        pv_block(o1, vb + 4096, pa0, pa1, pa2, pa3);
    }
    l += __shfl_xor(l, 32);
    if (hi == 0) wsf[32 + r32] = 1.f / l;
    LDS_WAIT();
    bf16* Ow = WSP(bf16, WS_OATT) + ((size_t)b * SEQ + q0 + wid * 32) * 512 + h * 64 + r32;
#pragma unroll
    for (int r = 0; r < 16; ++r) { const int qrow = crow(r, hi); const float f = wsf[32 + qrow]; Ow[(size_t)qrow * 512] = (bf16)f2bf(o0[r] * f); Ow[(size_t)qrow * 512 + 32] = (bf16)f2bf(o1[r] * f); }
    LDS_WAIT();
    __syncthreads();
}

constexpr int AD_KCS = 1040, AD_VDS = 4160, AD_QRS = 592;
constexpr int AD_K = 0, AD_V = 36 * AD_KCS  , AD_Q = AD_V + 8 * AD_VDS  , AD_WS = AD_Q + 32 * AD_QRS  , AD_QN = AD_WS + 8 * 256  ;
__device__ __forceinline__ void attn_decode_unit(Frame& F, int s, int split) {
    const int tid = tid_fresh(), lane = tid & 63, wid = F.wave, r32 = lane & 31, hi = lane >> 5;
    LAS unsigned char* L = F.lds;
    LAS float* wsf = (LAS float*)(L + AD_WS) + wid * 64;
    {
        LAS float* qn = (LAS float*)(L + AD_QN);
        for (int i = tid; i < 2048; i += 512) qn[i] = bf2f(WSP(bf16, WS_QSN)[(size_t)s * 2048 + i]);
        __syncthreads();
        const int r = tid & 255, lh = tid >> 8; const bf16* WK = WSP(bf16, WS_WKV);
        for (int h = 0; h < 8; ++h) { float a0 = 0.f, a1 = 0.f;
#pragma unroll 8
            for (int d = 0; d < 64; ++d) { const float w = bf2f(WK[(size_t)(h * 64 + d) * 256 + r]); a0 += w * qn[(2 * lh) * 512 + h * 64 + d]; a1 += w * qn[(2 * lh + 1) * 512 + h * 64 + d]; }
            *(LAS bf16*)(L + AD_Q + ((2 * lh) * 8 + h) * AD_QRS + r * 2) = (bf16)f2bf(a0 * SCL2); *(LAS bf16*)(L + AD_Q + ((2 * lh + 1) * 8 + h) * AD_QRS + r * 2) = (bf16)f2bf(a1 * SCL2); }
        for (int i = tid; i < 1024; i += 512) { const int row = i >> 5, j = i & 31; *(LAS bf16*)(L + AD_Q + row * AD_QRS + (256 + j) * 2) = WSP(bf16, WS_QSR)[((size_t)s * 32 + row) * 32 + j]; }
        __syncthreads();
    }
    const unsigned vb0 = (unsigned)(size_t)(L + AD_V) + wid * AD_VDS + ((lane >> 4) & 1) * 32 + (lane & 3) * 8 + (4 * hi + ((lane & 15) >> 2)) * 64;
    const LAS unsigned char* kp = L + AD_K + hi * AD_KCS + r32 * 16;
    const LAS unsigned char* qp = L + AD_Q + r32 * AD_QRS + hi * 16;
    float m = -1e30f, l = 0.f; f32x16 o = {};
    const int NTL = 64 + (split == 1 ? 1 : 0);
    f32x4 kreg[8], rreg;
#define AD_LOAD(tile) do { const int pg_ = F.ptab()[s * 64 + split * 32 + ((tile) >> 1)]; const size_t rb_ = (size_t)pg_ * 128 + ((tile) & 1) * 64; \
        _Pragma("unroll") for (int j = 0; j < 8; ++j) { const int g_ = j * 512 + tid; kreg[j] = *(const f32x4*)(F.cache_kv() + (rb_ + (g_ >> 6)) * 256 + (g_ & 63) * 4); } \
        rreg = *(const f32x4*)(F.cache_kr() + (rb_ + (tid >> 3)) * 32 + (tid & 7) * 4); } while (0)
    AD_LOAD(0);
    for (int t = 0; t < NTL; ++t) {
        __syncthreads();
        if (t < 64) {
#pragma unroll
            for (int j = 0; j < 8; ++j) { const int g = j * 512 + tid, key = g >> 6, i = g & 63; v2u w; w.x = pk2(kreg[j][0], kreg[j][1]); w.y = pk2(kreg[j][2], kreg[j][3]);
                *(LAS v2u*)(L + AD_K + (i >> 1) * AD_KCS + key * 16 + (i & 1) * 8) = w;
                *(LAS v2u*)(L + AD_V + (i >> 3) * AD_VDS + (key >> 4) * 1024 + (key & 15) * 64 + (i & 7) * 8) = w; }
            { const int key = tid >> 3, i = tid & 7; v2u w; w.x = pk2(rreg[0], rreg[1]); w.y = pk2(rreg[2], rreg[3]); *(LAS v2u*)(L + AD_K + (32 + (i >> 1)) * AD_KCS + key * 16 + (i & 1) * 8) = w; }
        } else {
#pragma unroll
            for (int j = 0; j < 8; ++j) { const int g = j * 512 + tid, key = g >> 6, i = g & 63; v2u w = {0u, 0u}; if (key < 4) w = *(const v2u*)(WSP(bf16, WS_CKV) + ((size_t)MP + s * 4 + key) * 256 + 4 * i);
                *(LAS v2u*)(L + AD_K + (i >> 1) * AD_KCS + key * 16 + (i & 1) * 8) = w;
                *(LAS v2u*)(L + AD_V + (i >> 3) * AD_VDS + (key >> 4) * 1024 + (key & 15) * 64 + (i & 7) * 8) = w; }
            { const int key = tid >> 3, i = tid & 7; v2u w = {0u, 0u}; if (key < 4) w = *(const v2u*)(WSP(bf16, WS_KRS) + ((size_t)s * 4 + key) * 32 + 4 * i); *(LAS v2u*)(L + AD_K + (32 + (i >> 1)) * AD_KCS + key * 16 + (i & 1) * 8) = w; }
        }
        __syncthreads();
        if (t + 1 < 64) AD_LOAD(t + 1);
        f32x16 p0 = {}, p1 = {};
#pragma unroll 6
        for (int d0 = 0; d0 < 18; ++d0) { const bf16x8 a0 = *(const LAS bf16x8*)(kp + d0 * 2 * AD_KCS), a1 = *(const LAS bf16x8*)(kp + d0 * 2 * AD_KCS + 512), bq = *(const LAS bf16x8*)(qp + d0 * 32);
            p0 = __builtin_amdgcn_mfma_f32_32x32x16_bf16(a0, bq, p0, 0, 0, 0); p1 = __builtin_amdgcn_mfma_f32_32x32x16_bf16(a1, bq, p1, 0, 0, 0); }
        if (t == 64) {
#pragma unroll
            for (int r = 0; r < 16; ++r) { if (crow(r, hi) > (r32 >> 3)) p0[r] = -INFINITY; p1[r] = -INFINITY; } }
        float alpha; bf16x8 pa0, pa1, pa2, pa3;
        softmax_step(p0, p1, m, l, alpha, pa0, pa1, pa2, pa3);
        if (hi == 0) wsf[r32] = alpha;
        LDS_WAIT();
#pragma unroll
        for (int r = 0; r < 16; ++r) o[r] *= wsf[crow(r, hi)];
        LDS_WAIT();
        pv_block(o, vb0, pa0, pa1, pa2, pa3);
    }
#undef AD_LOAD
    l += __shfl_xor(l, 32);
    float* OP = WSP(float, WS_OPART) + ((size_t)(s * 2 + split) * 32) * 256 + wid * 32 + r32;
#pragma unroll
    for (int r = 0; r < 16; ++r) OP[(size_t)crow(r, hi) * 256] = o[r];
    if (wid == 0 && hi == 0) { float* ML = WSP(float, WS_ML) + ((size_t)(s * 2 + split) * 32 + r32) * 2; ML[0] = m; ML[1] = l; }
    __syncthreads();
}

__device__ __forceinline__ void p6_row(Frame& F, int row, const int lane) {
    bf16* A = WSP(bf16, WS_AMIX) + (size_t)row * 1024;
    {
        const float* y = WSP(float, WS_YSSD) + (size_t)row * 512; const bf16* z = WSP(bf16, WS_PROJ) + (size_t)row * NPROJ;
        float v[8]; float s2 = 0.f;
#pragma unroll
        for (int j = 0; j < 2; ++j) { f32x4 yy = *(const f32x4*)(y + 4 * lane + 256 * j); const v2u zz = *(const v2u*)(z + 4 * lane + 256 * j);
            const v2u xx = *(const v2u*)(WSP(bf16, WS_XBC) + (size_t)row * 1024 + 4 * lane + 256 * j); const float Dh = F.d_skip()[(4 * lane + 256 * j) >> 6];
            yy[0] += Dh * bflo(xx.x); yy[1] += Dh * bfhi(xx.x); yy[2] += Dh * bflo(xx.y); yy[3] += Dh * bfhi(xx.y);
            v[4 * j] = yy[0] * siluf(bflo(zz.x)); v[4 * j + 1] = yy[1] * siluf(bfhi(zz.x)); v[4 * j + 2] = yy[2] * siluf(bflo(zz.y)); v[4 * j + 3] = yy[3] * siluf(bfhi(zz.y)); }
#pragma unroll
        for (int e = 0; e < 8; ++e) s2 += v[e] * v[e];
        const float rstd = 1.f / sqrtf(wave_sum(s2) * (1.f / 512.f) + EPS);
#pragma unroll
        for (int j = 0; j < 2; ++j) { const f32x4 g = *(const f32x4*)(F.g_ssd() + 4 * lane + 256 * j); v2u w; w.x = pk2(v[4 * j] * rstd * g[0], v[4 * j + 1] * rstd * g[1]); w.y = pk2(v[4 * j + 2] * rstd * g[2], v[4 * j + 3] * rstd * g[3]);
            *(v2u*)(A + 4 * lane + 256 * j) = w; }
    }
    float v[8];
    { const bf16* o = WSP(bf16, WS_OATT) + (size_t)row * 512;
#pragma unroll
      for (int j = 0; j < 2; ++j) { const v2u w = *(const v2u*)(o + 4 * lane + 256 * j); v[4 * j] = bflo(w.x); v[4 * j + 1] = bfhi(w.x); v[4 * j + 2] = bflo(w.y); v[4 * j + 3] = bfhi(w.y); } }
    float s2 = 0.f;
#pragma unroll
    for (int e = 0; e < 8; ++e) s2 += v[e] * v[e];
    const float rstd = 1.f / sqrtf(wave_sum(s2) * (1.f / 512.f) + EPS);
#pragma unroll
    for (int j = 0; j < 2; ++j) { const f32x4 g = *(const f32x4*)(F.g_attn() + 4 * lane + 256 * j); v2u w; w.x = pk2(v[4 * j] * rstd * g[0], v[4 * j + 1] * rstd * g[1]); w.y = pk2(v[4 * j + 2] * rstd * g[2], v[4 * j + 3] * rstd * g[3]);
        *(v2u*)(A + 512 + 4 * lane + 256 * j) = w; }
}

__device__ __forceinline__ void sample_ov_tile(Frame& F, int tile, const int lane) {
    const int r32 = lane & 31, hi = lane >> 5, rb = tile >> 4, h = (tile >> 1) & 7, cb = tile & 1;
    const int rs = 32 * rb + r32, s = rs >> 2, q = (rs & 3) * 8 + h;
    const float* ml0 = WSP(float, WS_ML) + ((size_t)(s * 2 + 0) * 32 + q) * 2; const float* ml1 = WSP(float, WS_ML) + ((size_t)(s * 2 + 1) * 32 + q) * 2;
    const float m0 = ml0[0], l0 = ml0[1], m1 = ml1[0], l1 = ml1[1], M = fmaxf(m0, m1), e0 = __builtin_amdgcn_exp2f(m0 - M), e1 = __builtin_amdgcn_exp2f(m1 - M), inv = 1.f / (e0 * l0 + e1 * l1), w0 = e0 * inv, w1 = e1 * inv;
    const float* P0 = WSP(float, WS_OPART) + ((size_t)(s * 2 + 0) * 32 + q) * 256 + 8 * hi; const float* P1 = WSP(float, WS_OPART) + ((size_t)(s * 2 + 1) * 32 + q) * 256 + 8 * hi;
    const bf16* Bw = WSP(bf16, WS_WKV) + (size_t)(512 + h * 64 + 32 * cb + r32) * 256 + 8 * hi;
    f32x16 acc = {};
#pragma unroll 4
    for (int d0 = 0; d0 < 16; ++d0) {
        const f32x4 a0 = *(const f32x4*)(P0 + 16 * d0), a1 = *(const f32x4*)(P0 + 16 * d0 + 4), b0 = *(const f32x4*)(P1 + 16 * d0), b1 = *(const f32x4*)(P1 + 16 * d0 + 4);
        v4u w; w.x = pk2(a0[0] * w0 + b0[0] * w1, a0[1] * w0 + b0[1] * w1); w.y = pk2(a0[2] * w0 + b0[2] * w1, a0[3] * w0 + b0[3] * w1);
        w.z = pk2(a1[0] * w0 + b1[0] * w1, a1[1] * w0 + b1[1] * w1); w.w = pk2(a1[2] * w0 + b1[2] * w1, a1[3] * w0 + b1[3] * w1);
        const bf16x8 bq = *(const bf16x8*)(Bw + 16 * d0);
        acc = __builtin_amdgcn_mfma_f32_32x32x16_bf16(__builtin_bit_cast(bf16x8, w), bq, acc, 0, 0, 0);
    }
    bf16* O = WSP(bf16, WS_OATT) + ((size_t)MP + 32 * rb) * 512 + h * 64 + 32 * cb + r32;
#pragma unroll
    for (int r = 0; r < 16; ++r) O[(size_t)crow(r, hi) * 512] = (bf16)f2bf(acc[r]);
}

constexpr int SA_BKS = 2064, SA_BVS = 4112, SA_XVS = 4112;
constexpr int SA_BK = 0, SA_BV = 16 * SA_BKS  , SA_XV = SA_BV + 8 * SA_BVS  , SA_TAB = SA_XV + 16 * SA_XVS  ;
static_assert(SA_TAB + 6144 <= PHASE_LDS, "SSD chunk LDS map");
__device__ __forceinline__ bf16x8 tr_frag(unsigned addr) {
    s16x4 lo, hi;
    asm volatile("ds_read_b64_tr_b16 %0,%1" : "=&v"(lo) : "v"(addr) : "memory");
    asm volatile("ds_read_b64_tr_b16 %0,%1 offset:512" : "=&v"(hi) : "v"(addr) : "memory");
    asm volatile("s_waitcnt lgkmcnt(0)" ::: "memory");
    return (bf16x8){lo[0], lo[1], lo[2], lo[3], hi[0], hi[1], hi[2], hi[3]};
}
__device__ __forceinline__ void ssd_chunk_unit(Frame& F, int u) {
    const int tid = tid_fresh(), lane = tid & 63, wid = F.wave, r32 = lane & 31, hi = lane >> 5;
    const int b = u >> 7, c = (u >> 1) & 63, g = u & 1; const size_t row0 = (size_t)b * SEQ + c * 128;
    LAS unsigned char* L = F.lds; const bf16* XBC = WSP(bf16, WS_XBC);
    LAS float* T_acs = (LAS float*)(L + SA_TAB); LAS float* T_dt = T_acs + 512; LAS float* T_te = T_acs + 1024;
    __syncthreads();
#pragma unroll
    for (int k = 0; k < 4; ++k) { const int q = k * 512 + tid, j = q >> 4, c16 = q & 15; const v4u w = *(const v4u*)(XBC + (row0 + j) * 1024 + 512 + g * 128 + 8 * c16);
        *(LAS v4u*)(L + SA_BK + c16 * SA_BKS + j * 16) = w;
        *(LAS v4u*)(L + SA_BV + ((c16 >> 2) * 2 + (j >> 6)) * SA_BVS + ((j & 63) >> 4) * 1024 + (j & 15) * 64 + (c16 & 3) * 16) = w; }
#pragma unroll
    for (int k = 0; k < 8; ++k) { const int q = k * 512 + tid, j = q >> 5, c32 = q & 31; const v4u w = *(const v4u*)(XBC + (row0 + j) * 1024 + g * 256 + 8 * c32);
        *(LAS v4u*)(L + SA_XV + (((c32 >> 3) * 2 + ((c32 >> 2) & 1)) * 2 + (j >> 6)) * SA_XVS + ((j & 63) >> 4) * 1024 + (j & 15) * 64 + (c32 & 3) * 16) = w; }
    if (wid < 4) {
        const int hh = wid, h = g * 4 + hh; const float a = -__expf(F.a_log()[h]); const float* DT = WSP(float, WS_DT);
        const float d0 = DT[(row0 + 2 * lane) * 8 + h], d1 = DT[(row0 + 2 * lane + 1) * 8 + h];
        const float v0 = d0 * a, v1 = d1 * a, s = v0 + v1; float incl = s;
#pragma unroll
        for (int o = 1; o < 64; o <<= 1) { const float t = __shfl_up(incl, o); if (lane >= o) incl += t; }
        const float a0 = incl - s + v0, a1 = incl, tot = __shfl(incl, 63);
        T_acs[hh * 128 + 2 * lane] = a0; T_acs[hh * 128 + 2 * lane + 1] = a1; T_dt[hh * 128 + 2 * lane] = d0; T_dt[hh * 128 + 2 * lane + 1] = d1;
        T_te[hh * 128 + 2 * lane] = __expf(tot - a0) * d0; T_te[hh * 128 + 2 * lane + 1] = __expf(tot - a1) * d1;
        WSP(float, WS_EACS)[(row0 + 2 * lane) * 8 + h] = __expf(a0); WSP(float, WS_EACS)[(row0 + 2 * lane + 1) * 8 + h] = __expf(a1);
        if (lane == 63) WSP(float, WS_CD)[((size_t)b * 64 + c) * 8 + h] = __expf(incl);
    }
    __syncthreads();
    const int hh = wid >> 1, h = g * 4 + hh;
    const unsigned lanepart = ((lane >> 4) & 1) * 32 + (lane & 3) * 8 + (4 * hi + ((lane & 15) >> 2)) * 64;
    const unsigned lbase = (unsigned)(size_t)L;
#pragma unroll 1
    for (int ibi = 0; ibi < 2; ++ibi) {
        const int ib = (wid & 1) ? (ibi == 0 ? 1 : 2) : (ibi == 0 ? 0 : 3);
        const int i = 32 * ib + r32;
        bf16x8 cq[8];
#pragma unroll
        for (int d0 = 0; d0 < 8; ++d0) cq[d0] = *(const bf16x8*)(XBC + (row0 + i) * 1024 + 768 + g * 128 + 16 * d0 + 8 * hi);
        const float ai = T_acs[hh * 128 + i];
        f32x16 o0 = {}, o1 = {};
        for (int jt = 0; jt <= (ib >> 1); ++jt) {
            const LAS unsigned char* kp = L + SA_BK + hi * SA_BKS + (64 * jt + r32) * 16;
            f32x16 p0 = {}, p1 = {};
#pragma unroll
            for (int d0 = 0; d0 < 8; ++d0) { const bf16x8 a0 = *(const LAS bf16x8*)(kp + d0 * 2 * SA_BKS), a1 = *(const LAS bf16x8*)(kp + d0 * 2 * SA_BKS + 512);
                p0 = __builtin_amdgcn_mfma_f32_32x32x16_bf16(a0, cq[d0], p0, 0, 0, 0); p1 = __builtin_amdgcn_mfma_f32_32x32x16_bf16(a1, cq[d0], p1, 0, 0, 0); }
#pragma unroll
            for (int r = 0; r < 16; ++r) { const int j = 64 * jt + crow(r, hi), j2 = j + 32;
                p0[r] *= (j <= i) ? __expf(ai - T_acs[hh * 128 + j]) * T_dt[hh * 128 + j] : 0.f;
                p1[r] *= (j2 <= i) ? __expf(ai - T_acs[hh * 128 + j2]) * T_dt[hh * 128 + j2] : 0.f; }
            v4u w0, w1, w2, w3;
            w0.x = cvtpk_s(p0[0], p0[1]); w0.y = cvtpk_s(p0[2], p0[3]); w0.z = cvtpk_s(p0[4], p0[5]); w0.w = cvtpk_s(p0[6], p0[7]);
            w1.x = cvtpk_s(p0[8], p0[9]); w1.y = cvtpk_s(p0[10], p0[11]); w1.z = cvtpk_s(p0[12], p0[13]); w1.w = cvtpk_s(p0[14], p0[15]);
            w2.x = cvtpk_s(p1[0], p1[1]); w2.y = cvtpk_s(p1[2], p1[3]); w2.z = cvtpk_s(p1[4], p1[5]); w2.w = cvtpk_s(p1[6], p1[7]);
            w3.x = cvtpk_s(p1[8], p1[9]); w3.y = cvtpk_s(p1[10], p1[11]); w3.z = cvtpk_s(p1[12], p1[13]); w3.w = cvtpk_s(p1[14], p1[15]);
            const bf16x8 pa0 = __builtin_bit_cast(bf16x8, w0), pa1 = __builtin_bit_cast(bf16x8, w1), pa2 = __builtin_bit_cast(bf16x8, w2), pa3 = __builtin_bit_cast(bf16x8, w3);
            const unsigned vb = lbase + SA_XV + ((hh * 2 + 0) * 2 + jt) * SA_XVS + lanepart;
            pv_block(o0, vb, pa0, pa1, pa2, pa3);
            pv_block(o1, vb + 2 * SA_XVS, pa0, pa1, pa2, pa3);
        }
        float* Y = WSP(float, WS_YSSD) + (row0 + 32 * ib) * 512 + h * 64 + r32;
#pragma unroll
        for (int r = 0; r < 16; ++r) { Y[(size_t)crow(r, hi) * 512] = o0[r]; Y[(size_t)crow(r, hi) * 512 + 32] = o1[r]; }
    }
    {
        const int pb = wid & 1;
        f32x16 acc[4] = {};
#pragma unroll 2
        for (int ks = 0; ks < 8; ++ks) { const int jt = ks >> 2, rg = ks & 3, jb = 64 * jt + 16 * rg;
            const bf16x8 xa = tr_frag(lbase + SA_XV + ((hh * 2 + pb) * 2 + jt) * SA_XVS + rg * 1024 + lanepart);
            v4u w; const v4u xw = __builtin_bit_cast(v4u, xa);
            { const f32x4 t0 = *(const LAS f32x4*)(T_te + hh * 128 + jb + 4 * hi), t1 = *(const LAS f32x4*)(T_te + hh * 128 + jb + 8 + 4 * hi);
              w.x = cvtpk_s(bflo(xw.x) * t0[0], bfhi(xw.x) * t0[1]); w.y = cvtpk_s(bflo(xw.y) * t0[2], bfhi(xw.y) * t0[3]);
              w.z = cvtpk_s(bflo(xw.z) * t1[0], bfhi(xw.z) * t1[1]); w.w = cvtpk_s(bflo(xw.w) * t1[2], bfhi(xw.w) * t1[3]); }
            const bf16x8 af = __builtin_bit_cast(bf16x8, w);
#pragma unroll
            for (int nb = 0; nb < 4; ++nb) { const bf16x8 bfr = tr_frag(lbase + SA_BV + (nb * 2 + jt) * SA_BVS + rg * 1024 + lanepart);
                acc[nb] = __builtin_amdgcn_mfma_f32_32x32x16_bf16(af, bfr, acc[nb], 0, 0, 0); }
        }
        float* S = WSP(float, WS_SCH) + ((((size_t)b * 64 + c) * 8 + h) * 64 + 32 * pb) * 128 + r32;
#pragma unroll
        for (int nb = 0; nb < 4; ++nb)
#pragma unroll
            for (int r = 0; r < 16; ++r) S[(size_t)crow(r, hi) * 128 + 32 * nb] = acc[nb][r];
    }
}
__device__ __forceinline__ void ssd_scan(Frame& F) {
    const int tid = tid_fresh();
    const float* SCH = WSP(float, WS_SCH); const float* CD = WSP(float, WS_CD); bf16* HP = WSP(bf16, WS_HP);
    for (int e = F.vcu * 512 + tid; e < 131072; e += F.G * 512) {
        const int b = e >> 16, h = (e >> 13) & 7, pn = e & 8191;
        float H = 0.f;
        for (int c0 = 0; c0 < 64; c0 += 8) {
            float sv[8], dv[8];
#pragma unroll
            for (int k = 0; k < 8; ++k) { const size_t ci = ((size_t)b * 64 + c0 + k) * 8 + h; sv[k] = SCH[ci * 8192 + pn]; dv[k] = CD[ci]; }
#pragma unroll
            for (int k = 0; k < 8; ++k) { const size_t ci = ((size_t)b * 64 + c0 + k) * 8 + h; HP[ci * 8192 + pn] = (bf16)f2bf(H); H = dv[k] * H + sv[k]; }
        }
        F.out[O_SSP + ((size_t)(b * 8 + h)) * 8192 + pn] = H;
    }
}
__device__ __forceinline__ void ssd_off_unit(Frame& F, int u) {
    const int lane = tid_fresh() & 63, wid = F.wave, r32 = lane & 31, hi = lane >> 5;
    const int b = u >> 7, c = (u >> 1) & 63, g = u & 1; const size_t row0 = (size_t)b * SEQ + c * 128;
    if (c == 0) return;
    const bf16* XBC = WSP(bf16, WS_XBC); const int hh = wid >> 1, h = g * 4 + hh;
    const bf16* HPh = WSP(bf16, WS_HP) + (((size_t)b * 64 + c) * 8 + h) * 8192;
    const float* EA = WSP(float, WS_EACS);
#pragma unroll 1
    for (int ibi = 0; ibi < 2; ++ibi) {
        const int ib = (wid & 1) * 2 + ibi, i = 32 * ib + r32;
        bf16x8 ca[8];
#pragma unroll
        for (int d0 = 0; d0 < 8; ++d0) ca[d0] = *(const bf16x8*)(XBC + (row0 + i) * 1024 + 768 + g * 128 + 16 * d0 + 8 * hi);
        float ea[16];
#pragma unroll
        for (int r = 0; r < 16; ++r) ea[r] = EA[(row0 + 32 * ib + crow(r, hi)) * 8 + h];
#pragma unroll
        for (int pb = 0; pb < 2; ++pb) {
            f32x16 acc = {};
#pragma unroll
            for (int d0 = 0; d0 < 8; ++d0) { const bf16x8 bq = *(const bf16x8*)(HPh + (size_t)(32 * pb + r32) * 128 + 16 * d0 + 8 * hi); acc = __builtin_amdgcn_mfma_f32_32x32x16_bf16(ca[d0], bq, acc, 0, 0, 0); }
            float* Y = WSP(float, WS_YSSD) + (row0 + 32 * ib) * 512 + h * 64 + 32 * pb + r32;
#pragma unroll
            for (int r = 0; r < 16; ++r) Y[(size_t)crow(r, hi) * 512] += ea[r] * acc[r];
        }
    }
}

struct SEpiRes { const float* base; float* out; const float* ada; int goff;
    __device__ __forceinline__ void operator()(int rs, int col, float v) const { out[(size_t)(MP + rs) * 1024 + col] = base[(size_t)rs * 1024 + col] + ada[(size_t)(2 + (rs >> 2)) * 6144 + goff + col] * v; } };
struct SEpiUp { bf16* U;
    __device__ __forceinline__ void operator()(int rs, int col, float v) const { const float a = v > 0.f ? v : 0.f; U[(size_t)(MP + rs) * 4096 + col] = (bf16)f2bf(a * a); } };
template <int KS, class EPI> __device__ __forceinline__ void sgemm_sample(Frame& F, const bf16* A, const bf16* Bt, int N, int K, const EPI& epi) {
    const int lane = tid_fresh() & 63, r32 = lane & 31, hi = lane >> 5, wid = F.wave;
    constexpr int TPB = 8 / KS;
    const int T = 16 * (N >> 5), kchunk = K / KS;
    LAS float* red = (LAS float*)F.lds;
    for (int base = F.vcu * TPB; base < T; base += F.G * TPB) {
        const int tile = base + wid / KS, ks = wid % KS; const bool live = tile < T;
        const int mb = tile & 15, nbk = tile >> 4;
        f32x16 acc = {};
        if (live) {
            const bf16* Ap = A + (size_t)(32 * mb + r32) * K + ks * kchunk + 8 * hi; const bf16* Bp = Bt + (size_t)(32 * nbk + r32) * K + ks * kchunk + 8 * hi;
#pragma unroll 8
            for (int k0 = 0; k0 < kchunk; k0 += 16) { const bf16x8 a = *(const bf16x8*)(Ap + k0), bq = *(const bf16x8*)(Bp + k0); acc = __builtin_amdgcn_mfma_f32_32x32x16_bf16(a, bq, acc, 0, 0, 0); }
        }
        if (KS > 1) {
            __syncthreads();
            if (ks != 0) {
#pragma unroll
                for (int r = 0; r < 16; ++r) red[(wid * 16 + r) * 64 + lane] = acc[r]; }
            __syncthreads();
            if (ks == 0) {
#pragma unroll
                for (int q = 1; q < KS; ++q)
#pragma unroll
                    for (int r = 0; r < 16; ++r) acc[r] += red[((wid + q) * 16 + r) * 64 + lane]; }
        }
        if (live && ks == 0) {
#pragma unroll
            for (int r = 0; r < 16; ++r) epi(32 * mb + crow(r, hi), 32 * nbk + r32, acc[r]); }
    }
    if (KS > 1) __syncthreads();
}

constexpr int MG_AK = 0, MG_AV = 24576, MG_AWS = 40960, MG_IMG = 43008, MG_ROPE = 32768, MG_RCS = 1040, MG_IMGSZ = MG_ROPE + 4 * MG_RCS  , MG_Q = MG_IMG + 2 * MG_IMGSZ  ,
              MG_P = MG_Q + 32 * AD_QRS  , MG_PMAX = MG_P + 4096, MG_ALPHA = MG_PMAX + 256, MG_MBUF = MG_ALPHA + 128, MG_PGS = MG_MBUF + 128, MG_NEWK = MG_PGS + 128, MG_END = MG_NEWK + 4 * 576;
static_assert(MG_END <= PHASE_LDS && MG_IMGSZ % 16 == 0 && MG_Q % 16 == 0 && MG_P % 16 == 0, "merged attention LDS map");
__device__ __forceinline__ unsigned dimg_off(unsigned row, unsigned ch) { const unsigned f = ((row & 3u) << 2) | ((row >> 2) & 3u); return 512u * row + 16u * ((ch & 16u) | ((ch ^ f) & 15u)); }
struct DecRegs { f32x4 k[4]; f32x4 r; };
__device__ __forceinline__ void dec_issue(LAS unsigned char* L, const float* ck, const float* cr, int x, int tid, DecRegs& R) {
    asm volatile("" : "+v"(tid));
    const int pg = ((const LAS int*)(L + MG_PGS))[x >> 2]; const size_t rb = (size_t)pg * 128 + (x & 3) * 32;
#pragma unroll
    for (int q = 0; q < 4; ++q) { const int g = q * 512 + tid; const float* a = ck + (rb + (g >> 6)) * 256 + (g & 63) * 4; asm volatile("global_load_dwordx4 %0, %1, off nt" : "=&v"(R.k[q]) : "v"(a) : "memory"); }
    { const float* a = cr + (rb + ((tid & 255) >> 3)) * 32 + (tid & 7) * 4; asm volatile("global_load_dwordx4 %0, %1, off nt" : "=&v"(R.r) : "v"(a) : "memory"); }
}
__device__ __forceinline__ void dec_write(const LAS unsigned char* nk, LAS unsigned char* img, int x, int tid, const DecRegs& R) {
    asm volatile("" : "+v"(tid));
    const int k0 = 32 * (x & 1);
    if (x < 128) {
#pragma unroll
        for (int q = 0; q < 4; ++q) { const int g = q * 512 + tid, key = k0 + (g >> 6), i = g & 63; v2u w; w.x = pk2(R.k[q][0], R.k[q][1]); w.y = pk2(R.k[q][2], R.k[q][3]);
            *(LAS v2u*)(img + dimg_off(key, i >> 1) + (i & 1) * 8) = w; }
        if (tid < 256) { const int key = k0 + (tid >> 3), i = tid & 7; v2u w; w.x = pk2(R.r[0], R.r[1]); w.y = pk2(R.r[2], R.r[3]); *(LAS v2u*)(img + MG_ROPE + (i >> 1) * MG_RCS + key * 16 + (i & 1) * 8) = w; }
    } else {
#pragma unroll
        for (int q = 0; q < 4; ++q) { const int g = q * 512 + tid, key = k0 + (g >> 6), i = g & 63; v2u w = {0u, 0u}; if (key < 4) w = *(const LAS v2u*)(nk + key * 576 + 8 * i);
            *(LAS v2u*)(img + dimg_off(key, i >> 1) + (i & 1) * 8) = w; }
        if (tid < 256) { const int key = k0 + (tid >> 3), i = tid & 7; v2u w = {0u, 0u}; if (key < 4) w = *(const LAS v2u*)(nk + key * 576 + 512 + 8 * i); *(LAS v2u*)(img + MG_ROPE + (i >> 1) * MG_RCS + key * 16 + (i & 1) * 8) = w; }
    }
}
__device__ __forceinline__ void dec_qk_softmax(LAS unsigned char* L, const LAS unsigned char* img, int lane, bool newkeys) {
    asm volatile("" : "+v"(lane));
    const int r32 = lane & 31, hi = lane >> 5;
    const LAS unsigned char* qp = L + MG_Q + r32 * AD_QRS + hi * 16;
    const unsigned fk = ((r32 & 3u) << 2) | ((r32 >> 2) & 3u);
    const LAS unsigned char* krow = img + 512 * r32;
    f32x16 p0 = {}, p1 = {};
#pragma unroll 2
    for (int d0 = 0; d0 < 16; ++d0) { const unsigned ch = 2 * d0 + hi, co = 16u * ((ch & 16u) | ((ch ^ fk) & 15u));
        const bf16x8 a0 = *(const LAS bf16x8*)(krow + co), a1 = *(const LAS bf16x8*)(krow + 16384 + co), bq = *(const LAS bf16x8*)(qp + d0 * 32);
        p0 = __builtin_amdgcn_mfma_f32_32x32x16_bf16(a0, bq, p0, 0, 0, 0); p1 = __builtin_amdgcn_mfma_f32_32x32x16_bf16(a1, bq, p1, 0, 0, 0); }
#pragma unroll
    for (int d0 = 16; d0 < 18; ++d0) { const LAS unsigned char* rp = img + MG_ROPE + (2 * (d0 - 16) + hi) * MG_RCS + r32 * 16;
        const bf16x8 a0 = *(const LAS bf16x8*)rp, a1 = *(const LAS bf16x8*)(rp + 512), bq = *(const LAS bf16x8*)(qp + d0 * 32);
        p0 = __builtin_amdgcn_mfma_f32_32x32x16_bf16(a0, bq, p0, 0, 0, 0); p1 = __builtin_amdgcn_mfma_f32_32x32x16_bf16(a1, bq, p1, 0, 0, 0); }
    if (newkeys) {
#pragma unroll
        for (int r = 0; r < 16; ++r) { if (crow(r, hi) > (r32 >> 3)) p0[r] = -INFINITY; p1[r] = -INFINITY; } }
    LAS float* mb = (LAS float*)(L + MG_MBUF);
    const float rm = rowmax32(p0, p1), mo = mb[r32], mn = fmaxf(mo, rm);
    if (hi == 0) { ((LAS float*)(L + MG_ALPHA))[r32] = __builtin_amdgcn_exp2f(mo - mn); mb[r32] = mn; }
#pragma unroll
    for (int r = 0; r < 16; ++r) { p0[r] = __builtin_amdgcn_exp2f(p0[r] - mn); p1[r] = __builtin_amdgcn_exp2f(p1[r] - mn); }
    v4u w0, w1, w2, w3;
    w0.x = cvtpk_s(p0[0], p0[1]); w0.y = cvtpk_s(p0[2], p0[3]); w0.z = cvtpk_s(p0[4], p0[5]); w0.w = cvtpk_s(p0[6], p0[7]);
    w1.x = cvtpk_s(p0[8], p0[9]); w1.y = cvtpk_s(p0[10], p0[11]); w1.z = cvtpk_s(p0[12], p0[13]); w1.w = cvtpk_s(p0[14], p0[15]);
    w2.x = cvtpk_s(p1[0], p1[1]); w2.y = cvtpk_s(p1[2], p1[3]); w2.z = cvtpk_s(p1[4], p1[5]); w2.w = cvtpk_s(p1[6], p1[7]);
    w3.x = cvtpk_s(p1[8], p1[9]); w3.y = cvtpk_s(p1[10], p1[11]); w3.z = cvtpk_s(p1[12], p1[13]); w3.w = cvtpk_s(p1[14], p1[15]);
    *(LAS v4u*)(L + MG_P + 0 * 1024 + lane * 16) = w0; *(LAS v4u*)(L + MG_P + 1 * 1024 + lane * 16) = w1; *(LAS v4u*)(L + MG_P + 2 * 1024 + lane * 16) = w2; *(LAS v4u*)(L + MG_P + 3 * 1024 + lane * 16) = w3;
}
__device__ __forceinline__ void dec_pv(LAS unsigned char* L, const LAS unsigned char* img, int lane, int wid, float& l, f32x16& o) {
    asm volatile("" : "+v"(lane));
    const int r32 = lane & 31, hi = lane >> 5;
    const LAS float* al = (const LAS float*)(L + MG_ALPHA);
    v4u pw[4];
#pragma unroll
    for (int ks = 0; ks < 4; ++ks) pw[ks] = *(const LAS v4u*)(L + MG_P + ks * 1024 + lane * 16);
    const unsigned blk = (lane >> 4) & 1, q = (lane & 15) >> 2, p = lane & 3;
    const unsigned ch = 4 * wid + 2 * blk + (p >> 1);
    const unsigned a_t0 = (unsigned)(size_t)img + dimg_off(4 * hi + q, ch) + 8 * (p & 1), a_t1 = (unsigned)(size_t)img + dimg_off(4 * hi + 8 + q, ch) + 8 * (p & 1);
    s16x4 lo[4], hh[4];
#pragma unroll
    for (int ks = 0; ks < 4; ++ks) {
        asm volatile("ds_read_b64_tr_b16 %0,%1 offset:%c2" : "=&v"(lo[ks]) : "v"(a_t0), "i"(ks * 8192) : "memory");
        asm volatile("ds_read_b64_tr_b16 %0,%1 offset:%c2" : "=&v"(hh[ks]) : "v"(a_t1), "i"(ks * 8192) : "memory"); }
    const float aq = al[r32];
#pragma unroll
    for (int r = 0; r < 16; ++r) o[r] *= al[crow(r, hi)];
    float sum = 0.f;
#pragma unroll
    for (int ks = 0; ks < 4; ++ks) sum += (bflo(pw[ks].x) + bfhi(pw[ks].x)) + (bflo(pw[ks].y) + bfhi(pw[ks].y)) + (bflo(pw[ks].z) + bfhi(pw[ks].z)) + (bflo(pw[ks].w) + bfhi(pw[ks].w));
    sum += __shfl_xor(sum, 32);
    l = l * aq + sum;
    asm volatile("s_waitcnt lgkmcnt(0)" ::: "memory"); __builtin_amdgcn_sched_barrier(0);
#define PKV(k) (bf16x8){lo[k][0], lo[k][1], lo[k][2], lo[k][3], hh[k][0], hh[k][1], hh[k][2], hh[k][3]}
    o = __builtin_amdgcn_mfma_f32_32x32x16_bf16(__builtin_bit_cast(bf16x8, pw[0]), PKV(0), o, 0, 0, 0);
    o = __builtin_amdgcn_mfma_f32_32x32x16_bf16(__builtin_bit_cast(bf16x8, pw[1]), PKV(1), o, 0, 0, 0);
    o = __builtin_amdgcn_mfma_f32_32x32x16_bf16(__builtin_bit_cast(bf16x8, pw[2]), PKV(2), o, 0, 0, 0);
    o = __builtin_amdgcn_mfma_f32_32x32x16_bf16(__builtin_bit_cast(bf16x8, pw[3]), PKV(3), o, 0, 0, 0);
#undef PKV
}
__device__ __forceinline__ void glds16(const void* gsrc, unsigned lds_dst) { unsigned keep;
    asm volatile("s_mov_b32 %0, m0\n\ts_mov_b32 m0, %2\n\ts_nop 0\n\tglobal_load_lds_dwordx4 %1, off\n\ts_mov_b32 m0, %0" : "=&s"(keep) : "v"(gsrc), "s"(lds_dst) : "memory"); }
__device__ __forceinline__ void att_tile(LAS unsigned char* L, int buf, int jb, int lane, int wid, const bf16x8 (&qr)[6], float& m, float& l, f32x16& o0, f32x16& o1) {
    asm volatile("" : "+v"(lane));
    const int r32 = lane & 31, hi = lane >> 5, qrel = wid * 32 + r32;
    if (jb >= 0 && wid * 32 + 31 < 64 * jb) return;
    LAS float* wsf = (LAS float*)(L + MG_AWS) + wid * 64;
    const LAS unsigned char* kp = L + MG_AK + buf * 12288 + hi * 1024 + r32 * 16;
    f32x16 p0 = {}, p1 = {};
#pragma unroll
    for (int d0 = 0; d0 < 6; ++d0) { const bf16x8 a0 = *(const LAS bf16x8*)(kp + d0 * 2048), a1 = *(const LAS bf16x8*)(kp + d0 * 2048 + 512);
        p0 = __builtin_amdgcn_mfma_f32_32x32x16_bf16(a0, qr[d0], p0, 0, 0, 0); p1 = __builtin_amdgcn_mfma_f32_32x32x16_bf16(a1, qr[d0], p1, 0, 0, 0); }
    if (jb >= 0) {
#pragma unroll
        for (int r = 0; r < 16; ++r) { const int kv = 64 * jb + crow(r, hi); if (kv > qrel) p0[r] = -INFINITY; if (kv + 32 > qrel) p1[r] = -INFINITY; } }
    float alpha; bf16x8 pa0, pa1, pa2, pa3;
    softmax_step(p0, p1, m, l, alpha, pa0, pa1, pa2, pa3);
    if (__any(alpha != 1.f)) {
        if (hi == 0) wsf[r32] = alpha;
        LDS_WAIT();
#pragma unroll
        for (int r = 0; r < 16; ++r) { const float f = wsf[crow(r, hi)]; o0[r] *= f; o1[r] *= f; }
        LDS_WAIT();
    }
    const unsigned vb = (unsigned)(size_t)(L + MG_AV) + buf * 8192 + ((lane >> 4) & 1) * 32 + (lane & 3) * 8 + (4 * hi + ((lane & 15) >> 2)) * 64;
    pv_block(o0, vb, pa0, pa1, pa2, pa3);
    pv_block(o1, vb + 4096, pa0, pa1, pa2, pa3);
}
#define DEC_PRE(g, RR) do { if ((MODE & 2) && !(MODE & 16) && (g) < 2 * NST) dec_write(L + MG_NEWK, L + MG_IMG + (((g) >> 1) & 1) * MG_IMGSZ, (g), tid, RR); } while (0)
#define DEC_POST(g, RR) do { const int j_ = (g) >> 1; \
        if (!(MODE & 4)) {} else if ((g) & 1) { if (j_ < NST && wid == (j_ & 7)) dec_qk_softmax(L, L + MG_IMG + (j_ & 1) * MG_IMGSZ, lane, j_ == 64); } \
        else if (j_ >= 1 && j_ - 1 < NST) dec_pv(L, L + MG_IMG + ((j_ - 1) & 1) * MG_IMGSZ, lane, wid, ld, od); } while (0)
template <int MODE> __device__ __forceinline__ void p5_merged_round(Frame& F, int v) {
    const int tid = tid_fresh(), lane = tid & 63, wid = F.wave, r32 = lane & 31, hi = lane >> 5;
    LAS unsigned char* L = F.lds;
    const int s = v >> 1, split = v & 1, NST = 64 + (split == 1 ? 1 : 0);
    __syncthreads();
    {
        LAS float* qn = (LAS float*)L;
        for (int i = tid; i < 2048; i += 512) qn[i] = bf2f(WSP(bf16, WS_QSN)[(size_t)s * 2048 + i]);
        __syncthreads();
        const int r = tid & 255, lh = tid >> 8; const bf16* WK = WSP(bf16, WS_WKV);
        for (int h = 0; h < 8; ++h) { float a0 = 0.f, a1 = 0.f;
#pragma unroll 8
            for (int d = 0; d < 64; ++d) { const float w = bf2f(WK[(size_t)(h * 64 + d) * 256 + r]); a0 += w * qn[(2 * lh) * 512 + h * 64 + d]; a1 += w * qn[(2 * lh + 1) * 512 + h * 64 + d]; }
            *(LAS bf16*)(L + MG_Q + ((2 * lh) * 8 + h) * AD_QRS + r * 2) = (bf16)f2bf(a0 * SCL2); *(LAS bf16*)(L + MG_Q + ((2 * lh + 1) * 8 + h) * AD_QRS + r * 2) = (bf16)f2bf(a1 * SCL2); }
        for (int i = tid; i < 1024; i += 512) { const int row = i >> 5, j = i & 31; *(LAS bf16*)(L + MG_Q + row * AD_QRS + (256 + j) * 2) = WSP(bf16, WS_QSR)[((size_t)s * 32 + row) * 32 + j]; }
        if (tid < 288) { const int key = tid / 72, c = tid % 72;
            const v2u w = c < 64 ? *(const v2u*)(WSP(bf16, WS_CKV) + ((size_t)MP + s * 4 + key) * 256 + 4 * c) : *(const v2u*)(WSP(bf16, WS_KRS) + ((size_t)s * 4 + key) * 32 + 4 * (c - 64));
            *(LAS v2u*)(L + MG_NEWK + key * 576 + 8 * c) = w; }
        if (tid < 32) { ((LAS float*)(L + MG_MBUF))[tid] = -1e30f; ((LAS int*)(L + MG_PGS))[tid] = F.ptab()[s * 64 + split * 32 + tid]; }
        __syncthreads();
    }
    DecRegs RA, RB;
    const float* ck_ = F.cache_kv(); const float* cr_ = F.cache_kr();
    if (MODE & 2) { dec_issue(L, ck_, cr_, 0, tid, RA); dec_issue(L, ck_, cr_, 1, tid, RB); } else { RA.r = (f32x4){0.f, 0.f, 0.f, 0.f}; for (int q = 0; q < 4; ++q) RA.k[q] = RA.r; RB = RA; }
    float ld = 0.f; f32x16 od = {};
    int g = 0;
#pragma unroll 1
    for (int uu = 0; uu < 2; ++uu) {
        const int bh = v >> 4, qb = uu == 0 ? (v & 15) : 31 - (v & 15);
        const int b = bh >> 3, h = bh & 7, q0 = qb * 256, NT = 4 * (qb + 1), qrel = wid * 32 + r32;
        const bf16* Qw = WSP(bf16, WS_QP) + ((size_t)bh * SEQ + q0 + wid * 32 + r32) * 96 + hi * 8;
        bf16x8 qr[6];
#pragma unroll
        for (int d0 = 0; d0 < 6; ++d0) qr[d0] = *(const bf16x8*)(Qw + d0 * 16);
        asm volatile("" : "+v"(qr[0]), "+v"(qr[1]), "+v"(qr[2]), "+v"(qr[3]), "+v"(qr[4]), "+v"(qr[5]));
        const v4u* Kg = (const v4u*)(WSP(bf16, WS_KP) + (size_t)bh * 128 * 6144);
        const v4u* Vg = (const v4u*)(WSP(bf16, WS_VP) + (size_t)bh * 128 * 4096);
        LAS float* wsf = (LAS float*)(L + MG_AWS) + wid * 64;
#define ATT_DMA(tt, bb) do { glds16(Kg + (size_t)(tt) * 768 + wid * 64 + lane, (unsigned)__builtin_amdgcn_readfirstlane((int)(lbase_ + MG_AK + (bb) * 12288 + wid * 1024))); \
        glds16(Kg + (size_t)(tt) * 768 + (8 + (wid & 3)) * 64 + lane, (unsigned)__builtin_amdgcn_readfirstlane((int)(lbase_ + MG_AK + (bb) * 12288 + (8 + (wid & 3)) * 1024)));     \
        glds16(Vg + (size_t)(tt) * 512 + wid * 64 + lane, (unsigned)__builtin_amdgcn_readfirstlane((int)(lbase_ + MG_AV + (bb) * 8192 + wid * 1024))); } while (0)
        const unsigned lbase_ = (unsigned)(size_t)L;
        ATT_DMA(0, 0);
        float m = -1e30f, l = 0.f; f32x16 o0 = {}, o1 = {};
#pragma unroll 1
#define MG_STEP(tt, RR) do { \
            if ((MODE & 2) && (tt) >= 2 && g + 1 < 128) asm volatile("s_waitcnt vmcnt(8)" ::: "memory");     \
            else asm volatile("s_waitcnt vmcnt(0)" ::: "memory"); \
            asm volatile("" : "+v"(RR.k[0]), "+v"(RR.k[1]), "+v"(RR.k[2]), "+v"(RR.k[3]), "+v"(RR.r)); \
            DEC_PRE(g, RR); \
            if ((MODE & 2) && (tt) > 0 && g + 1 < 128) asm volatile("s_waitcnt vmcnt(5) lgkmcnt(0)\n\ts_barrier" ::: "memory"); \
            else asm volatile("s_waitcnt vmcnt(0) lgkmcnt(0)\n\ts_barrier" ::: "memory"); \
            if ((tt) + 1 < NT) ATT_DMA((tt) + 1, ((tt) + 1) & 1); \
            asm volatile("" ::: "memory"); \
            if ((MODE & 2) && g + 2 < 128) dec_issue(L, ck_, cr_, g + 2, tid, RR);     \
            asm volatile("" ::: "memory"); \
            if (MODE & 1) att_tile(L, (tt) & 1, (tt) - (NT - 4), lane, wid, qr, m, l, o0, o1); \
            DEC_POST(g, RR); ++g; } while (0)
        for (int t = 0; t < NT; t += 2) { MG_STEP(t, RA); MG_STEP(t + 1, RB); }
#undef MG_STEP
        l += __shfl_xor(l, 32);
        if (hi == 0) wsf[32 + r32] = 1.f / l;
        LDS_WAIT();
        bf16* Ow = WSP(bf16, (MODE & 8) ? WS_U : WS_OATT) + ((size_t)b * SEQ + q0 + wid * 32) * 512 + h * 64 + r32;
#pragma unroll
        for (int r = 0; r < 16; ++r) { const int qrow = crow(r, hi); const float f = wsf[32 + qrow]; Ow[(size_t)qrow * 512] = (bf16)f2bf(o0[r] * f); Ow[(size_t)qrow * 512 + 32] = (bf16)f2bf(o1[r] * f); }
        LDS_WAIT();
#undef ATT_DMA
    }
#pragma unroll 1
    for (; g <= 2 * NST; ) {
        asm volatile("s_waitcnt vmcnt(0)" ::: "memory"); asm volatile("" : "+v"(RA.k[0]), "+v"(RA.k[1]), "+v"(RA.k[2]), "+v"(RA.k[3]), "+v"(RA.r));
        DEC_PRE(g, RA); __syncthreads(); if ((MODE & 2) && g + 2 < 128) dec_issue(L, ck_, cr_, g + 2, tid, RA); DEC_POST(g, RA); ++g;
        asm volatile("s_waitcnt vmcnt(0)" ::: "memory"); asm volatile("" : "+v"(RB.k[0]), "+v"(RB.k[1]), "+v"(RB.k[2]), "+v"(RB.k[3]), "+v"(RB.r));
        DEC_PRE(g, RB); __syncthreads(); if ((MODE & 2) && g + 2 < 128) dec_issue(L, ck_, cr_, g + 2, tid, RB); DEC_POST(g, RB); ++g;
    }
    float* OP = WSP(float, (MODE & 8) ? WS_X2 : WS_OPART) + ((size_t)(s * 2 + split) * 32) * 256 + wid * 32 + r32;
#pragma unroll
    for (int r = 0; r < 16; ++r) OP[(size_t)crow(r, hi) * 256] = od[r];
    if (wid == 0 && hi == 0) { float* ML = WSP(float, (MODE & 8) ? WS_X2 + 16 * MiB : WS_ML) + ((size_t)(s * 2 + split) * 32 + r32) * 2; ML[0] = ((const LAS float*)(L + MG_MBUF))[r32]; ML[1] = ld; }
    __syncthreads();
}


#ifndef PROBE
#define PROBE (-1)
#endif
#define GWDEF const int gw = F.vcu * NWAVES + F.wave, NGW = F.G * NWAVES
__device__ __forceinline__ void ph0(Frame& F) { p0_prologue(F); }
struct RowsP1 { const float* xp; const float* xs; const float* ada; bf16* H;
    __device__ __forceinline__ const float* x(int m) const { return m < MP ? xp + (size_t)m * DM : xs + (size_t)(m - MP) * DM; }
    __device__ __forceinline__ const float* sc(int m) const { return ada + (size_t)arow_of(m) * 6144 + 1024; }
    __device__ __forceinline__ const float* sh(int m) const { return ada + (size_t)arow_of(m) * 6144; }
    __device__ __forceinline__ void* o(int m) const { return H + (size_t)m * 1024; } };
__device__ __forceinline__ void ph1(Frame& F) { GWDEF; const int lane = tid_fresh() & 63; const RowsP1 R{F.xp(), F.xs(), WSP(float, WS_ADA), WSP(bf16, WS_H1)}; const float* g = F.g_mix();
    for (int m = gw; m < MT; m += 4 * NGW) { if (m + 3 * NGW < MT) norm_mod_rows4<true>(R, g, m, NGW, lane); else for (int mm = m; mm < MT; mm += NGW) norm_mod_row<true>(R.x(mm), g, R.sc(mm), R.sh(mm), R.o(mm), lane); } }
__device__ __forceinline__ void ph2(Frame& F) { pg8::Gemm g{WSP(bf16, WS_H1), WSP(bf16, WS_WIN), MT, NPROJ, 1024}; pg8::StaticOrder S; S.init(MT, NPROJ, F.G, (int)blockIdx.x);
    pg8::EpiProj E{WSP(bf16, WS_PROJ), WSP(float, WS_DTRAW)};
    pg8::gemm_phase<pg8::EpiProj, pg8::StaticOrder, true, true>(F.lds, g, S, E); }
__device__ __forceinline__ void ph3(Frame& F) { GWDEF; const int lane = tid_fresh() & 63; for (int m = gw; m < MT; m += NGW) p3_row(F, m, lane); }
__device__ __forceinline__ void ph4_gemms(Frame& F) {
    { int Kk = 256; asm volatile("" : "+s"(Kk)); pg8::Gemm g{WSP(bf16, WS_CKV), WSP(bf16, WS_WKV), MP, 1024, Kk}; pg8::StaticOrder S; S.init(MP, 1024, F.G, (int)blockIdx.x);
      pg8::EpiKV E{WSP(bf16, WS_KP), WSP(bf16, WS_VP)};
      pg8::gemm_phase<pg8::EpiKV, pg8::StaticOrder, true, true>(F.lds, g, S, E); }
    __syncthreads();
    { int Kq = 384; asm volatile("" : "+s"(Kq)); pg8::Gemm g{WSP(bf16, WS_QN), WSP(bf16, WS_WUQ), MT, 768, Kq}; pg8::StaticOrder S; S.init(MT, 768, F.G, (int)blockIdx.x);
      pg8::EpiQ E{WSP(bf16, WS_QP), WSP(bf16, WS_QSN), WSP(bf16, WS_QSR), WSP(float, WS_CS), SCL2};
      pg8::gemm_phase<pg8::EpiQ, pg8::StaticOrder, true, true>(F.lds, g, S, E); } }
__device__ __forceinline__ void ph4_ssd(Frame& F) { for (int u = F.vcu; u < 256; u += F.G) ssd_chunk_unit(F, u); }
__device__ __forceinline__ void ph4(Frame& F) { ph4_gemms(F); if (PROBE == 25) ph4_gemms(F); ph4_ssd(F); if (PROBE == 26) ph4_ssd(F); }
__device__ __forceinline__ void ph5_a(Frame& F) { ssd_scan(F); for (int u = F.vcu; u < 1024; u += F.G) ssd_sample_unit(F, u); __syncthreads(); }
__device__ __forceinline__ void ph5_dec(Frame& F) { for (int u = F.vcu; u < 256; u += F.G) attn_decode_unit(F, u >> 1, u & 1); }
__device__ __forceinline__ void ph5_att(Frame& F) { for (int v = F.vcu; v < 256; v += F.G) { attn_prompt_unit(F, v >> 4, v & 15); attn_prompt_unit(F, v >> 4, 31 - (v & 15)); } }
__device__ __forceinline__ void ph5_m(Frame& F) { for (int v = F.vcu; v < 256; v += F.G) p5_merged_round<7>(F, v); }
#if PROBE >= 100
__device__ __forceinline__ void ph5_var(Frame& F) { for (int v = F.vcu; v < 256; v += F.G) p5_merged_round<(PROBE - 100) | 8>(F, v); }
#else
__device__ __forceinline__ void ph5_var(Frame& F) {}
#endif
#ifndef MERGED
#define MERGED 1
#endif
__device__ __forceinline__ void ph5(Frame& F) { ph5_a(F); if (PROBE == 20) ph5_a(F);
    if (MERGED) { ph5_m(F); if (PROBE == 23) ph5_m(F); if (PROBE >= 100) ph5_var(F); }
    else { ph5_dec(F); if (PROBE == 21) ph5_dec(F); ph5_att(F); if (PROBE == 22) ph5_att(F); } }
__device__ __forceinline__ void ph6(Frame& F) { { GWDEF; const int lane = tid_fresh() & 63; for (int t = gw; t < 256; t += NGW) sample_ov_tile(F, t, lane); }
    for (int u = F.vcu; u < 256; u += F.G) ssd_off_unit(F, u); }
__device__ __forceinline__ void ph7(Frame& F) { GWDEF; const int lane = tid_fresh() & 63; for (int m = gw; m < MT; m += NGW) p6_row(F, m, lane); }
__device__ __forceinline__ void ph8(Frame& F) { pg8::Gemm g{WSP(bf16, WS_AMIX), WSP(bf16, WS_WOUT), MP, 1024, 1024}; pg8::StaticOrder S; S.init(MP, 1024, F.G, (int)blockIdx.x);
    pg8::EpiRes E{F.xp(), F.xs(), WSP(float, WS_X1), WSP(float, WS_ADA), 2048};
    pg8::gemm_phase<pg8::EpiRes, pg8::StaticOrder, true, true>(F.lds, g, S, E);
    __syncthreads();
    SEpiRes SE{F.xs(), WSP(float, WS_X1), WSP(float, WS_ADA), 2048};
    sgemm_sample<4, SEpiRes>(F, WSP(bf16, WS_AMIX) + (size_t)MP * 1024, WSP(bf16, WS_WOUT), 1024, 1024, SE); }
struct RowsP9 { const float* X1; const float* ada; bf16* H;
    __device__ __forceinline__ const float* x(int m) const { return X1 + (size_t)m * 1024; }
    __device__ __forceinline__ const float* sc(int m) const { return ada + (size_t)arow_of(m) * 6144 + 4096; }
    __device__ __forceinline__ const float* sh(int m) const { return ada + (size_t)arow_of(m) * 6144 + 3072; }
    __device__ __forceinline__ void* o(int m) const { return H + (size_t)m * 1024; } };
__device__ __forceinline__ void ph9(Frame& F) { GWDEF; const int lane = tid_fresh() & 63; const RowsP9 R{WSP(float, WS_X1), WSP(float, WS_ADA), WSP(bf16, WS_H1)}; const float* g = F.g_mlp();
    for (int m = gw; m < MT; m += 4 * NGW) { if (m + 3 * NGW < MT) norm_mod_rows4<true>(R, g, m, NGW, lane); else for (int mm = m; mm < MT; mm += NGW) norm_mod_row<true>(R.x(mm), g, R.sc(mm), R.sh(mm), R.o(mm), lane); } }
__device__ __forceinline__ void ph10(Frame& F) { pg8::Gemm g{WSP(bf16, WS_H1), WSP(bf16, WS_WUP), MP, DFF, 1024}; pg8::StaticOrder S; S.init(MP, DFF, F.G, (int)blockIdx.x);
    pg8::EpiUp E{WSP(bf16, WS_U)};
    pg8::gemm_phase<pg8::EpiUp, pg8::StaticOrder, true, true>(F.lds, g, S, E);
    __syncthreads();
    SEpiUp SE{WSP(bf16, WS_U)};
    sgemm_sample<1, SEpiUp>(F, WSP(bf16, WS_H1) + (size_t)MP * 1024, WSP(bf16, WS_WUP), DFF, 1024, SE); }
__device__ __forceinline__ void ph11(Frame& F) { pg8::Gemm g{WSP(bf16, WS_U), WSP(bf16, WS_WDOWN), MP, 1024, DFF}; pg8::StaticOrder S; S.init(MP, 1024, F.G, (int)blockIdx.x);
    pg8::EpiRes E{WSP(float, WS_X1), WSP(float, WS_X1) + (size_t)MP * 1024, WSP(float, WS_X2), WSP(float, WS_ADA), 5120};
    pg8::gemm_phase<pg8::EpiRes, pg8::StaticOrder, true, true>(F.lds, g, S, E);
    __syncthreads();
    SEpiRes SE{WSP(float, WS_X1) + (size_t)MP * 1024, WSP(float, WS_X2), WSP(float, WS_ADA), 5120};
    sgemm_sample<4, SEpiRes>(F, WSP(bf16, WS_U) + (size_t)MP * 4096, WSP(bf16, WS_WDOWN), 1024, DFF, SE); }
struct RowsP12 { const float* X2; const float* adaf; float* out;
    __device__ __forceinline__ const float* x(int m) const { return X2 + (size_t)m * 1024; }
    __device__ __forceinline__ const float* sc(int m) const { return adaf + (size_t)arow_of(m) * 2048 + 1024; }
    __device__ __forceinline__ const float* sh(int m) const { return adaf + (size_t)arow_of(m) * 2048; }
    __device__ __forceinline__ void* o(int m) const { return m < MP ? out + O_YP + (size_t)m * 1024 : out + O_YS + (size_t)(m - MP) * 1024; } };
__device__ __forceinline__ void ph12(Frame& F) { GWDEF; const int lane = tid_fresh() & 63; const RowsP12 R{WSP(float, WS_X2), WSP(float, WS_ADAF), F.out}; const float* g = F.g_fin();
    for (int m = gw; m < MT; m += 4 * NGW) { if (m + 3 * NGW < MT) norm_mod_rows4<false>(R, g, m, NGW, lane); else for (int mm = m; mm < MT; mm += NGW) norm_mod_row<false>(R.x(mm), g, R.sc(mm), R.sh(mm), R.o(mm), lane); } }

__global__ void __launch_bounds__(NWAVES * 64, 2) hymba_fwd(Args args) {
    extern __shared__ __attribute__((aligned(16))) unsigned char lds[];
    Frame F;
    F.lds = (LAS unsigned char*)lds;
    F.MISC = (volatile LAS unsigned*)(F.lds + MISC_OFF);
    F.wave = __builtin_amdgcn_readfirstlane((int)threadIdx.x >> 6);
    F.G = gridDim.x; { const int bx = blockIdx.x; F.vcu = (F.G % 8 == 0) ? (bx % 8) * (F.G / 8) + bx / 8 : bx; }
    F.ws = args.ws; F.out = args.out; F.ctl = (unsigned*)(args.ws + WS_CTL);
    F.ap = &args;
    for (int u = threadIdx.x; u < (LDS_BYTES - LDSCTL_OFF) / 4; u += NWAVES * 64) ((LAS unsigned*)(F.lds + LDSCTL_OFF))[u] = 0u;
    __syncthreads();
    XcdBarrier bar; bar.bar = F.ctl + CW_BAR; bar.x = 0; bar.st = nullptr;
#if !MK_PER_PHASE
    bar = xcd_barrier_post(F.ctl + CW_BAR, F.MISC + 8);
#endif
    const int lo = args.ph_lo, hi = args.ph_hi;
#define IN(k) (lo <= (k) && (k) < hi)
#if MK_PER_PHASE
#define SEAM(k) do { } while (0)
#else
#define SEAM(k) do { if (IN(k) && IN((k) + 1)) xcd_barrier(bar); } while (0)
#endif
#ifndef PROBE
#define PROBE (-1)
#endif
#define RUN(k, call) do { if (IN(k)) { call; if (PROBE == (k)) { xcd_barrier(bar); call; } } } while (0)
    RUN(0, ph0(F));  SEAM(0);
    RUN(1, ph1(F));  SEAM(1);
    RUN(2, ph2(F));  SEAM(2);
    RUN(3, ph3(F));  SEAM(3);
    RUN(4, ph4(F));  SEAM(4);
    RUN(5, ph5(F));  SEAM(5);
    RUN(6, ph6(F));  SEAM(6);
    RUN(7, ph7(F));  SEAM(7);
    RUN(8, ph8(F));  SEAM(8);
    RUN(9, ph9(F));  SEAM(9);
    RUN(10, ph10(F)); SEAM(10);
    RUN(11, ph11(F)); SEAM(11);
    RUN(12, ph12(F));
#undef RUN
#undef IN
#undef SEAM
}

extern "C" void kernel_launch(void* const* d_in, const int* in_sizes, int n_in, void* d_out, int out_size, void* d_ws, size_t ws_size, hipStream_t stream) {
    static int grid = 0;
    if (grid == 0) {
        if (n_in != 32 || (size_t)out_size != O_END || ws_size < WS_END) { fprintf(stderr, "kernel_launch: unexpected shapes (n_in %d, out %d, ws %zu); nothing launched\n", n_in, out_size, ws_size); grid = -1; return; }
        int dev = 0, cus = 0, per_cu = 0;
        if (hipGetDevice(&dev) != hipSuccess || hipDeviceGetAttribute(&cus, hipDeviceAttributeMultiprocessorCount, dev) != hipSuccess) { fprintf(stderr, "kernel_launch: device query failed\n"); grid = -1; return; }
        if (hipFuncSetAttribute((const void*)hymba_fwd, hipFuncAttributeMaxDynamicSharedMemorySize, LDS_BYTES) != hipSuccess) { fprintf(stderr, "kernel_launch: hipFuncSetAttribute failed\n"); grid = -1; return; }
        if (hipOccupancyMaxActiveBlocksPerMultiprocessor(&per_cu, (const void*)hymba_fwd, NWAVES * 64, LDS_BYTES) != hipSuccess || per_cu < 1) fprintf(stderr, "kernel_launch: note: occupancy query reports %d workgroups per CU\n", per_cu);
        (void)hipGetLastError();
        grid = cus;
    }
    if (grid < 0) return;
    if (hipMemsetAsync((char*)d_ws + WS_CTL, 0, CTL_ZERO_BYTES, stream) != hipSuccess) { fprintf(stderr, "kernel_launch: memset failed\n"); return; }
    Args a{};
    for (int i = 0; i < 32; ++i) a.in[i] = d_in[i];
    a.out = (float*)d_out; a.ws = (unsigned char*)d_ws;
#if MK_PER_PHASE
    for (int p = 0; p < NPHASE; ++p) { a.ph_lo = p; a.ph_hi = p + 1; hipLaunchKernelGGL(hymba_fwd, dim3(grid), dim3(NWAVES * 64), LDS_BYTES, stream, a); }
#else
    a.ph_lo = 0; a.ph_hi = NPHASE;
    hipLaunchKernelGGL(hymba_fwd, dim3(grid), dim3(NWAVES * 64), LDS_BYTES, stream, a);
#endif
    const hipError_t le = hipPeekAtLastError();
    if (le != hipSuccess) fprintf(stderr, "kernel_launch: launch failed: %s\n", hipGetErrorName(le));
}
```

Before: 1.398 ms.

## Restructure sample GEMMs with LDS tiling, split-K partials, and pipeline phase-3 rows

Rewrites the decode-group GEMM as an LDS double-buffered 128x64 tile loop. Split-K now writes partials to a workspace buffer, and the residual plus norm consumers reduce those partials, replacing the old in-block LDS reduction. Phase 3 gains a software-pipelined load/compute path for prompt rows, and decode attention splits QK softmax across two waves per block with double-buffered max. Several unrelated changes together raise the risk of correctness and ordering issues, and they add extra global traffic for the partial sums.

```diff
diff --git a/kernel.hip b/kernel.hip
--- a/kernel.hip
+++ b/kernel.hip
@@ -263,7 +263,7 @@
 constexpr size_t WS_WIN = 2 * MiB, WS_WUQ = 7 * MiB, WS_WKV = 8 * MiB, WS_WOUT = 9 * MiB, WS_WUP = 11 * MiB, WS_WDOWN = 19 * MiB;
 constexpr size_t WS_ADA = 27 * MiB, WS_ADAF = 31 * MiB, WS_CS = 33 * MiB, WS_DTRAW = 35 * MiB, WS_DT = 36 * MiB, WS_QSN = 37 * MiB, WS_QSR = 38 * MiB, WS_KRS = 38 * MiB + 512 * 1024;
 constexpr size_t WS_OPART = 39 * MiB, WS_ML = 47 * MiB, WS_H1 = 48 * MiB, WS_PROJ = 82 * MiB, WS_XBC = 158 * MiB, WS_QN = 192 * MiB, WS_CKV = 206 * MiB;
-constexpr size_t WS_QP = 216 * MiB, WS_KP = 240 * MiB, WS_VP = 264 * MiB, WS_YSSD = 280 * MiB, WS_OATT = 314 * MiB, WS_AMIX = 332 * MiB, WS_X1 = 366 * MiB, WS_U = 432 * MiB, WS_X2 = 564 * MiB, WS_SCH = 632 * MiB, WS_HP = 664 * MiB, WS_CD = 680 * MiB, WS_EACS = 681 * MiB, WS_END = 682 * MiB;
+constexpr size_t WS_QP = 216 * MiB, WS_KP = 240 * MiB, WS_VP = 264 * MiB, WS_YSSD = 280 * MiB, WS_OATT = 314 * MiB, WS_AMIX = 332 * MiB, WS_X1 = 366 * MiB, WS_U = 432 * MiB, WS_X2 = 564 * MiB, WS_SCH = 632 * MiB, WS_HP = 664 * MiB, WS_CD = 680 * MiB, WS_EACS = 681 * MiB, WS_PART = 682 * MiB, WS_END = 690 * MiB;
 constexpr int CW_BAR = 4096;
 constexpr size_t O_YP = 0, O_YS = 16777216, O_KVP = 17301504, O_KRP = 21495808, O_CVP = 22020096, O_SSP = 22026240, O_KVS = 22157312, O_KRS = 22288384, O_CVS = 22304768, O_SSS = 22697984, O_END = 31086592;
 constexpr int PHASE_LDS = 143360, LDSCTL_OFF = PHASE_LDS, MISC_OFF = LDSCTL_OFF + 320, LDS_BYTES = 147456;
@@ -408,6 +408,7 @@
 
 __device__ __forceinline__ int tid_fresh() { int t = threadIdx.x; asm volatile("" : "+v"(t)); return t; }
 __device__ __forceinline__ int crow(int r, int hi) { return (r & 3) + 8 * (r >> 2) + 4 * hi; }
+__device__ __forceinline__ unsigned cvtpk_s(float lo, float hi) { typedef float f2 __attribute__((ext_vector_type(2))); typedef __bf16 b2 __attribute__((ext_vector_type(2))); f2 v = {lo, hi}; b2 b = __builtin_convertvector(v, b2); return __builtin_bit_cast(unsigned, b); }
 template <int MODE> __device__ __forceinline__ int srccol(int n) {
     if (MODE == 1) { if (n < 1536) return n; if (n < 2208) return n + 8; if (n < 2216) return n - 2208 + 1536; return -1; }
     if (MODE == 2) { return n < 512 ? (n >> 6) * 96 + (n & 63) : ((n - 512) >> 5) * 96 + 64 + ((n - 512) & 31); }
@@ -504,6 +505,23 @@
         else ((f32x4*)orow)[lane + 64 * j] = o; }
 }
 
+template <bool BF16OUT> __device__ __forceinline__ void reduce_norm_row(const float* base, const float* gate, const float* part, size_t plane, float* xout, const float* g, const float* sc, const float* sh, void* orow, int lane) {
+    f32x4 v[4]; float s2 = 0.f;
+#pragma unroll
+    for (int j = 0; j < 4; ++j) { const int c = 4 * lane + 256 * j;
+        const f32x4 p = (*(const f32x4*)(part + c) + *(const f32x4*)(part + plane + c)) + (*(const f32x4*)(part + 2 * plane + c) + *(const f32x4*)(part + 3 * plane + c));
+        v[j] = *(const f32x4*)(base + c) + *(const f32x4*)(gate + c) * p;
+        if (xout) *(f32x4*)(xout + c) = v[j];
+        s2 += (v[j][0] * v[j][0] + v[j][1] * v[j][1]) + (v[j][2] * v[j][2] + v[j][3] * v[j][3]); }
+    const float rstd = 1.f / sqrtf(wave_sum(s2) * (1.f / 1024.f) + EPS);
+#pragma unroll
+    for (int j = 0; j < 4; ++j) { const f32x4 gg = ((const f32x4*)g)[lane + 64 * j], cc = ((const f32x4*)sc)[lane + 64 * j], hh = ((const f32x4*)sh)[lane + 64 * j];
+        f32x4 o;
+#pragma unroll
+        for (int e = 0; e < 4; ++e) o[e] = v[j][e] * rstd * gg[e] * (1.f + cc[e]) + hh[e];
+        if (BF16OUT) { v2u w; w.x = pk2(o[0], o[1]); w.y = pk2(o[2], o[3]); ((v2u*)orow)[lane + 64 * j] = w; }
+        else ((f32x4*)orow)[lane + 64 * j] = o; }
+}
 template <bool BF16OUT, class RowFn> __device__ __forceinline__ void norm_mod_rows4(const RowFn& rf, const float* g, int m0, int stride, int lane) {
     f32x4 v[4][4]; float s2[4];
 #pragma unroll
@@ -596,6 +614,80 @@
     }
 }
 
+struct P3R { v4u x[2][4]; unsigned q[3]; v2u kv; bf16 k1, k2; float dtr, cs, sn; };
+__device__ __forceinline__ void p3_load(Frame& F, int row, const int lane, P3R& R) {
+    const bf16* PROJ = WSP(bf16, WS_PROJ); const bf16* P = PROJ + (size_t)row * NPROJ; const int i = lane & 15, t = row & 8191;
+#pragma unroll
+    for (int half = 0; half < 2; ++half)
+#pragma unroll
+        for (int j = 0; j < 4; ++j) R.x[half][j] = *(const v4u*)(PROJ + (size_t)(row - 3 + j) * NPROJ + 512 + half * 512 + 8 * lane);
+#pragma unroll
+    for (int j = 0; j < 3; ++j) R.q[j] = *(const unsigned*)(P + 1536 + 2 * lane + 128 * j);
+    R.kv = *(const v2u*)(P + 1920 + 4 * lane); R.k1 = P[2176 + i]; R.k2 = P[2176 + 16 + i];
+    R.dtr = WSP(float, WS_DTRAW)[(size_t)row * 8 + (lane & 7)];
+    R.cs = WSP(float, WS_CS)[((size_t)t * 16 + i) * 2]; R.sn = WSP(float, WS_CS)[((size_t)t * 16 + i) * 2 + 1];
+}
+__device__ __forceinline__ void p3_compute(Frame& F, int row, const int lane, const P3R& R) {
+    const int b = row >> 13, t = row & 8191;
+#pragma unroll
+    for (int half = 0; half < 2; ++half) {
+        const int c0 = half * 512 + 8 * lane;
+        float acc[8];
+        { const f32x4 b0 = *(const f32x4*)(F.conv_b() + c0), b1 = *(const f32x4*)(F.conv_b() + c0 + 4);
+#pragma unroll
+          for (int e = 0; e < 4; ++e) { acc[e] = b0[e]; acc[4 + e] = b1[e]; } }
+#pragma unroll
+        for (int j = 0; j < 4; ++j) { const v4u w = R.x[half][j];
+            const float xin[8] = {bflo(w.x), bfhi(w.x), bflo(w.y), bfhi(w.y), bflo(w.z), bfhi(w.z), bflo(w.w), bfhi(w.w)};
+            const f32x4 w0 = *(const f32x4*)(F.conv_w() + j * 1024 + c0), w1 = *(const f32x4*)(F.conv_w() + j * 1024 + c0 + 4);
+#pragma unroll
+            for (int e = 0; e < 4; ++e) { acc[e] += w0[e] * xin[e]; acc[4 + e] += w1[e] * xin[4 + e]; } }
+        v4u o; o.x = cvtpk_s(siluf(acc[0]), siluf(acc[1])); o.y = cvtpk_s(siluf(acc[2]), siluf(acc[3])); o.z = cvtpk_s(siluf(acc[4]), siluf(acc[5])); o.w = cvtpk_s(siluf(acc[6]), siluf(acc[7]));
+        *(v4u*)(WSP(bf16, WS_XBC) + (size_t)row * 1024 + c0) = o;
+        if (t >= SEQ - 3) { float* cdst = F.out + O_CVP + ((size_t)b * 3 + (t - (SEQ - 3))) * 1024 + c0; const v4u w = R.x[half][3];
+            *(f32x4*)cdst = (f32x4){bflo(w.x), bfhi(w.x), bflo(w.y), bfhi(w.y)}; *(f32x4*)(cdst + 4) = (f32x4){bflo(w.z), bfhi(w.z), bflo(w.w), bfhi(w.w)}; }
+    }
+    if (lane < 8) { const float x = R.dtr + F.dt_bias()[lane]; WSP(float, WS_DT)[(size_t)row * 8 + lane] = x > 20.f ? x : log1pf(__expf(x)); }
+    {
+        float v[6]; float s2 = 0.f;
+#pragma unroll
+        for (int j = 0; j < 3; ++j) { v[2 * j] = bflo(R.q[j]); v[2 * j + 1] = bfhi(R.q[j]); s2 += v[2 * j] * v[2 * j] + v[2 * j + 1] * v[2 * j + 1]; }
+        const float vk[4] = {bflo(R.kv.x), bfhi(R.kv.x), bflo(R.kv.y), bfhi(R.kv.y)};
+        float s2k = (vk[0] * vk[0] + vk[1] * vk[1]) + (vk[2] * vk[2] + vk[3] * vk[3]);
+#pragma unroll
+        for (int o = 1; o < 64; o <<= 1) { s2 += __shfl_xor(s2, o); s2k += __shfl_xor(s2k, o); }
+        const float rstd = 1.f / sqrtf(s2 * (1.f / 384.f) + EPS), rstdk = 1.f / sqrtf(s2k * (1.f / 256.f) + EPS);
+#pragma unroll
+        for (int j = 0; j < 3; ++j) { const int c = 2 * lane + 128 * j; *(unsigned*)(WSP(bf16, WS_QN) + (size_t)row * 384 + c) = cvtpk_s(v[2 * j] * rstd * F.g_q()[c], v[2 * j + 1] * rstd * F.g_q()[c + 1]); }
+        const f32x4 g = *(const f32x4*)(F.g_kv() + 4 * lane); f32x4 o;
+#pragma unroll
+        for (int e = 0; e < 4; ++e) o[e] = vk[e] * rstdk * g[e];
+        *(f32x4*)(F.out + O_KVP + (size_t)row * 256 + 4 * lane) = o;
+        v2u q; q.x = cvtpk_s(o[0], o[1]); q.y = cvtpk_s(o[2], o[3]); *(v2u*)(WSP(bf16, WS_CKV) + (size_t)row * 256 + 4 * lane) = q;
+    }
+    if (lane < 32) {
+        const float x1 = bf2f(R.k1), x2 = bf2f(R.k2); const float val = lane < 16 ? x1 * R.cs - x2 * R.sn : x1 * R.sn + x2 * R.cs;
+        F.out[O_KRP + (size_t)row * 32 + lane] = val; const bf16 vb = (bf16)f2bf(val);
+#pragma unroll
+        for (int h = 0; h < 8; ++h) WSP(bf16, WS_KP)[((((size_t)(b * 8 + h)) * 128 + (t >> 6)) * 12 + 8 + (lane >> 3)) * 512 + (t & 63) * 8 + (lane & 7)] = vb;
+    }
+}
+__device__ __forceinline__ void p3_all(Frame& F, int gw, int NGW, const int lane) {
+    P3R A, B; int m = gw;
+#define P3_BULK(mm) (((mm) & 8191) >= 3)
+    if (m < MP && P3_BULK(m)) p3_load(F, m, lane, A);
+    while (m < MP) {
+        const int m2 = m + NGW, m3 = m2 + NGW;
+        if (m2 < MP && P3_BULK(m2)) p3_load(F, m2, lane, B);
+        if (P3_BULK(m)) p3_compute(F, m, lane, A); else p3_row(F, m, lane);
+        if (m3 < MP && P3_BULK(m3)) p3_load(F, m3, lane, A);
+        if (m2 < MP) { if (P3_BULK(m2)) p3_compute(F, m2, lane, B); else p3_row(F, m2, lane); }
+        m = m3;
+    }
+#undef P3_BULK
+    for (int ms = MP + gw; ms < MT; ms += NGW) p3_row(F, ms, lane);
+}
+
 __device__ __forceinline__ void ssd_sample_unit(Frame& F, int u) {
     const int tid = tid_fresh(); const int s = u >> 3, h = u & 7, g = h >> 2, p = tid >> 3, nq = tid & 7;
     const float a = -__expf(F.a_log()[h]);
@@ -620,7 +712,6 @@
     for (int j = 0; j < 4; ++j) *(f32x4*)(F.out + O_SSS + so + 4 * j) = (f32x4){st[4 * j], st[4 * j + 1], st[4 * j + 2], st[4 * j + 3]};
 }
 
-__device__ __forceinline__ unsigned cvtpk_s(float lo, float hi) { typedef float f2 __attribute__((ext_vector_type(2))); typedef __bf16 b2 __attribute__((ext_vector_type(2))); f2 v = {lo, hi}; b2 b = __builtin_convertvector(v, b2); return __builtin_bit_cast(unsigned, b); }
 __device__ __forceinline__ float rowmax32(const f32x16& p0, const f32x16& p1) {
     float a = __builtin_fmaxf(__builtin_fmaxf(p0[0], p0[1]), p1[0]), b = __builtin_fmaxf(__builtin_fmaxf(p0[2], p0[3]), p1[1]); a = __builtin_fmaxf(__builtin_fmaxf(a, p1[2]), p1[3]);
 #pragma unroll
@@ -971,45 +1062,44 @@
     }
 }
 
-struct SEpiRes { const float* base; float* out; const float* ada; int goff;
-    __device__ __forceinline__ void operator()(int rs, int col, float v) const { out[(size_t)(MP + rs) * 1024 + col] = base[(size_t)rs * 1024 + col] + ada[(size_t)(2 + (rs >> 2)) * 6144 + goff + col] * v; } };
 struct SEpiUp { bf16* U;
     __device__ __forceinline__ void operator()(int rs, int col, float v) const { const float a = v > 0.f ? v : 0.f; U[(size_t)(MP + rs) * 4096 + col] = (bf16)f2bf(a * a); } };
-template <int KS, class EPI> __device__ __forceinline__ void sgemm_sample(Frame& F, const bf16* A, const bf16* Bt, int N, int K, const EPI& epi) {
-    const int lane = tid_fresh() & 63, r32 = lane & 31, hi = lane >> 5, wid = F.wave;
-    constexpr int TPB = 8 / KS;
-    const int T = 16 * (N >> 5), kchunk = K / KS;
-    LAS float* red = (LAS float*)F.lds;
-    for (int base = F.vcu * TPB; base < T; base += F.G * TPB) {
-        const int tile = base + wid / KS, ks = wid % KS; const bool live = tile < T;
-        const int mb = tile & 15, nbk = tile >> 4;
+struct SEpiPart { float* P; int N;
+    __device__ __forceinline__ void operator()(int rs, int col, float v) const { P[(size_t)rs * N + col] = v; } };
+constexpr int SG_AS = 128 * 16 + 16, SG_BS = 64 * 16 + 16, SG_BUF = 8 * SG_AS + 8 * SG_BS;
+template <int KS, class EPI> __device__ __forceinline__ void sgemm_sample(Frame& F, const bf16* A, const bf16* Bt, int N, int K, const EPI& epi0, float* part) {
+    const int tid = tid_fresh(), lane = tid & 63, r32 = lane & 31, hi = lane >> 5, wid = F.wave, wm = wid & 3, wn = wid >> 2;
+    LAS unsigned char* L = F.lds;
+    const int ntn = N >> 6, nitems = 4 * ntn * KS, kchunk = K / KS, nch = kchunk >> 6;
+    for (int it = F.vcu; it < nitems; it += F.G) {
+        const int ks = it % KS, tile = it / KS, tm = tile & 3, tn = tile >> 2;
+        const bf16* Ag0 = A + (size_t)(128 * tm + (tid >> 3)) * K + ks * kchunk + 8 * (tid & 7); const bf16* Ag1 = Ag0 + (size_t)64 * K;
+        const bf16* Bg = Bt + (size_t)(64 * tn + (tid >> 3)) * K + ks * kchunk + 8 * (tid & 7);
+        const int la0 = (tid & 7) * SG_AS + (tid >> 3) * 16, la1 = la0 + 64 * 16, lb = 8 * SG_AS + (tid & 7) * SG_BS + (tid >> 3) * 16;
+        v4u ra0 = *(const v4u*)Ag0, ra1 = *(const v4u*)Ag1, rb = *(const v4u*)Bg;
         f32x16 acc = {};
-        if (live) {
-            const bf16* Ap = A + (size_t)(32 * mb + r32) * K + ks * kchunk + 8 * hi; const bf16* Bp = Bt + (size_t)(32 * nbk + r32) * K + ks * kchunk + 8 * hi;
-#pragma unroll 8
-            for (int k0 = 0; k0 < kchunk; k0 += 16) { const bf16x8 a = *(const bf16x8*)(Ap + k0), bq = *(const bf16x8*)(Bp + k0); acc = __builtin_amdgcn_mfma_f32_32x32x16_bf16(a, bq, acc, 0, 0, 0); }
+        __syncthreads();
+        for (int c = 0; c < nch; ++c) {
+            LAS unsigned char* buf = L + (c & 1) * SG_BUF;
+            *(LAS v4u*)(buf + la0) = ra0; *(LAS v4u*)(buf + la1) = ra1; *(LAS v4u*)(buf + lb) = rb;
+            __syncthreads();
+            if (c + 1 < nch) { ra0 = *(const v4u*)(Ag0 + 64 * (c + 1)); ra1 = *(const v4u*)(Ag1 + 64 * (c + 1)); rb = *(const v4u*)(Bg + 64 * (c + 1)); }
+#pragma unroll
+            for (int k4 = 0; k4 < 4; ++k4) { const bf16x8 a = *(const LAS bf16x8*)(buf + (2 * k4 + hi) * SG_AS + (32 * wm + r32) * 16), bq = *(const LAS bf16x8*)(buf + 8 * SG_AS + (2 * k4 + hi) * SG_BS + (32 * wn + r32) * 16);
+                acc = __builtin_amdgcn_mfma_f32_32x32x16_bf16(a, bq, acc, 0, 0, 0); }
         }
-        if (KS > 1) {
-            __syncthreads();
-            if (ks != 0) {
-#pragma unroll
-                for (int r = 0; r < 16; ++r) red[(wid * 16 + r) * 64 + lane] = acc[r]; }
-            __syncthreads();
-            if (ks == 0) {
-#pragma unroll
-                for (int q = 1; q < KS; ++q)
-#pragma unroll
-                    for (int r = 0; r < 16; ++r) acc[r] += red[((wid + q) * 16 + r) * 64 + lane]; }
-        }
-        if (live && ks == 0) {
-#pragma unroll
-            for (int r = 0; r < 16; ++r) epi(32 * mb + crow(r, hi), 32 * nbk + r32, acc[r]); }
-    }
-    if (KS > 1) __syncthreads();
+        if (KS == 1) {
+#pragma unroll
+            for (int r = 0; r < 16; ++r) epi0(128 * tm + 32 * wm + crow(r, hi), 64 * tn + 32 * wn + r32, acc[r]);
+        } else { const SEpiPart ep{part + (size_t)ks * 512 * N, N};
+#pragma unroll
+            for (int r = 0; r < 16; ++r) ep(128 * tm + 32 * wm + crow(r, hi), 64 * tn + 32 * wn + r32, acc[r]); }
+    }
+    __syncthreads();
 }
 
 constexpr int MG_AK = 0, MG_AV = 24576, MG_AWS = 40960, MG_IMG = 43008, MG_ROPE = 32768, MG_RCS = 1040, MG_IMGSZ = MG_ROPE + 4 * MG_RCS  , MG_Q = MG_IMG + 2 * MG_IMGSZ  ,
-              MG_P = MG_Q + 32 * AD_QRS  , MG_PMAX = MG_P + 4096, MG_ALPHA = MG_PMAX + 256, MG_MBUF = MG_ALPHA + 128, MG_PGS = MG_MBUF + 128, MG_NEWK = MG_PGS + 128, MG_END = MG_NEWK + 4 * 576;
+              MG_P = MG_Q + 32 * AD_QRS  , MG_PMAX = MG_P + 4096, MG_ALPHA = MG_PMAX + 256, MG_MBUF = MG_ALPHA + 128, MG_PGS = MG_MBUF + 256, MG_FLAG = MG_PGS + 128, MG_NEWK = MG_FLAG + 16, MG_END = MG_NEWK + 4 * 576;
 static_assert(MG_END <= PHASE_LDS && MG_IMGSZ % 16 == 0 && MG_Q % 16 == 0 && MG_P % 16 == 0, "merged attention LDS map");
 __device__ __forceinline__ unsigned dimg_off(unsigned row, unsigned ch) { const unsigned f = ((row & 3u) << 2) | ((row >> 2) & 3u); return 512u * row + 16u * ((ch & 16u) | ((ch ^ f) & 15u)); }
 struct DecRegs { f32x4 k[4]; f32x4 r; };
@@ -1025,9 +1115,9 @@
     const int k0 = 32 * (x & 1);
     if (x < 128) {
 #pragma unroll
-        for (int q = 0; q < 4; ++q) { const int g = q * 512 + tid, key = k0 + (g >> 6), i = g & 63; v2u w; w.x = pk2(R.k[q][0], R.k[q][1]); w.y = pk2(R.k[q][2], R.k[q][3]);
+        for (int q = 0; q < 4; ++q) { const int g = q * 512 + tid, key = k0 + (g >> 6), i = g & 63; v2u w; w.x = cvtpk_s(R.k[q][0], R.k[q][1]); w.y = cvtpk_s(R.k[q][2], R.k[q][3]);
             *(LAS v2u*)(img + dimg_off(key, i >> 1) + (i & 1) * 8) = w; }
-        if (tid < 256) { const int key = k0 + (tid >> 3), i = tid & 7; v2u w; w.x = pk2(R.r[0], R.r[1]); w.y = pk2(R.r[2], R.r[3]); *(LAS v2u*)(img + MG_ROPE + (i >> 1) * MG_RCS + key * 16 + (i & 1) * 8) = w; }
+        if (tid < 256) { const int key = k0 + (tid >> 3), i = tid & 7; v2u w; w.x = cvtpk_s(R.r[0], R.r[1]); w.y = cvtpk_s(R.r[2], R.r[3]); *(LAS v2u*)(img + MG_ROPE + (i >> 1) * MG_RCS + key * 16 + (i & 1) * 8) = w; }
     } else {
 #pragma unroll
         for (int q = 0; q < 4; ++q) { const int g = q * 512 + tid, key = k0 + (g >> 6), i = g & 63; v2u w = {0u, 0u}; if (key < 4) w = *(const LAS v2u*)(nk + key * 576 + 8 * i);
@@ -1035,35 +1125,42 @@
         if (tid < 256) { const int key = k0 + (tid >> 3), i = tid & 7; v2u w = {0u, 0u}; if (key < 4) w = *(const LAS v2u*)(nk + key * 576 + 512 + 8 * i); *(LAS v2u*)(img + MG_ROPE + (i >> 1) * MG_RCS + key * 16 + (i & 1) * 8) = w; }
     }
 }
-__device__ __forceinline__ void dec_qk_softmax(LAS unsigned char* L, const LAS unsigned char* img, int lane, bool newkeys) {
+__device__ __forceinline__ void dec_qk_softmax(LAS unsigned char* L, const LAS unsigned char* img, int lane, int hf, int j, bool newkeys) {
     asm volatile("" : "+v"(lane));
     const int r32 = lane & 31, hi = lane >> 5;
     const LAS unsigned char* qp = L + MG_Q + r32 * AD_QRS + hi * 16;
     const unsigned fk = ((r32 & 3u) << 2) | ((r32 >> 2) & 3u);
-    const LAS unsigned char* krow = img + 512 * r32;
-    f32x16 p0 = {}, p1 = {};
-#pragma unroll 2
+    const LAS unsigned char* krow = img + 512 * (32 * hf + r32);
+    f32x16 p0 = {};
+#pragma unroll 4
     for (int d0 = 0; d0 < 16; ++d0) { const unsigned ch = 2 * d0 + hi, co = 16u * ((ch & 16u) | ((ch ^ fk) & 15u));
-        const bf16x8 a0 = *(const LAS bf16x8*)(krow + co), a1 = *(const LAS bf16x8*)(krow + 16384 + co), bq = *(const LAS bf16x8*)(qp + d0 * 32);
-        p0 = __builtin_amdgcn_mfma_f32_32x32x16_bf16(a0, bq, p0, 0, 0, 0); p1 = __builtin_amdgcn_mfma_f32_32x32x16_bf16(a1, bq, p1, 0, 0, 0); }
-#pragma unroll
-    for (int d0 = 16; d0 < 18; ++d0) { const LAS unsigned char* rp = img + MG_ROPE + (2 * (d0 - 16) + hi) * MG_RCS + r32 * 16;
-        const bf16x8 a0 = *(const LAS bf16x8*)rp, a1 = *(const LAS bf16x8*)(rp + 512), bq = *(const LAS bf16x8*)(qp + d0 * 32);
-        p0 = __builtin_amdgcn_mfma_f32_32x32x16_bf16(a0, bq, p0, 0, 0, 0); p1 = __builtin_amdgcn_mfma_f32_32x32x16_bf16(a1, bq, p1, 0, 0, 0); }
+        const bf16x8 a0 = *(const LAS bf16x8*)(krow + co), bq = *(const LAS bf16x8*)(qp + d0 * 32);
+        p0 = __builtin_amdgcn_mfma_f32_32x32x16_bf16(a0, bq, p0, 0, 0, 0); }
+#pragma unroll
+    for (int d0 = 16; d0 < 18; ++d0) { const bf16x8 a0 = *(const LAS bf16x8*)(img + MG_ROPE + (2 * (d0 - 16) + hi) * MG_RCS + (32 * hf + r32) * 16), bq = *(const LAS bf16x8*)(qp + d0 * 32);
+        p0 = __builtin_amdgcn_mfma_f32_32x32x16_bf16(a0, bq, p0, 0, 0, 0); }
     if (newkeys) {
 #pragma unroll
-        for (int r = 0; r < 16; ++r) { if (crow(r, hi) > (r32 >> 3)) p0[r] = -INFINITY; p1[r] = -INFINITY; } }
-    LAS float* mb = (LAS float*)(L + MG_MBUF);
-    const float rm = rowmax32(p0, p1), mo = mb[r32], mn = fmaxf(mo, rm);
-    if (hi == 0) { ((LAS float*)(L + MG_ALPHA))[r32] = __builtin_amdgcn_exp2f(mo - mn); mb[r32] = mn; }
-#pragma unroll
-    for (int r = 0; r < 16; ++r) { p0[r] = __builtin_amdgcn_exp2f(p0[r] - mn); p1[r] = __builtin_amdgcn_exp2f(p1[r] - mn); }
-    v4u w0, w1, w2, w3;
+        for (int r = 0; r < 16; ++r) if (hf != 0 || crow(r, hi) > (r32 >> 3)) p0[r] = -INFINITY; }
+    float rm = __builtin_fmaxf(__builtin_fmaxf(p0[0], p0[1]), p0[2]);
+#pragma unroll
+    for (int r = 3; r < 15; r += 2) rm = __builtin_fmaxf(__builtin_fmaxf(rm, p0[r]), p0[r + 1]);
+    rm = __builtin_fmaxf(rm, p0[15]);
+    { auto rr = __builtin_amdgcn_permlane32_swap(__float_as_uint(rm), __float_as_uint(rm), false, false); rm = fmaxf(__uint_as_float(rr[0]), __uint_as_float(rr[1])); }
+    LAS float* pmx = (LAS float*)(L + MG_PMAX); volatile LAS unsigned* flg = (volatile LAS unsigned*)(L + MG_FLAG); LAS float* mb = (LAS float*)(L + MG_MBUF);
+    if (hi == 0) pmx[hf * 32 + r32] = rm;
+    LDS_WAIT();
+    if (lane == 0) flg[hf] = (unsigned)(j + 1);
+    while (flg[1 - hf] != (unsigned)(j + 1)) __builtin_amdgcn_s_sleep(1);
+    asm volatile("" ::: "memory");
+    const float mo = mb[(j & 1) * 32 + r32], mn = fmaxf(mo, fmaxf(rm, pmx[(1 - hf) * 32 + r32]));
+    if (hf == 0 && hi == 0) { ((LAS float*)(L + MG_ALPHA))[r32] = __builtin_amdgcn_exp2f(mo - mn); mb[((j + 1) & 1) * 32 + r32] = mn; }
+#pragma unroll
+    for (int r = 0; r < 16; ++r) p0[r] = __builtin_amdgcn_exp2f(p0[r] - mn);
+    v4u w0, w1;
     w0.x = cvtpk_s(p0[0], p0[1]); w0.y = cvtpk_s(p0[2], p0[3]); w0.z = cvtpk_s(p0[4], p0[5]); w0.w = cvtpk_s(p0[6], p0[7]);
     w1.x = cvtpk_s(p0[8], p0[9]); w1.y = cvtpk_s(p0[10], p0[11]); w1.z = cvtpk_s(p0[12], p0[13]); w1.w = cvtpk_s(p0[14], p0[15]);
-    w2.x = cvtpk_s(p1[0], p1[1]); w2.y = cvtpk_s(p1[2], p1[3]); w2.z = cvtpk_s(p1[4], p1[5]); w2.w = cvtpk_s(p1[6], p1[7]);
-    w3.x = cvtpk_s(p1[8], p1[9]); w3.y = cvtpk_s(p1[10], p1[11]); w3.z = cvtpk_s(p1[12], p1[13]); w3.w = cvtpk_s(p1[14], p1[15]);
-    *(LAS v4u*)(L + MG_P + 0 * 1024 + lane * 16) = w0; *(LAS v4u*)(L + MG_P + 1 * 1024 + lane * 16) = w1; *(LAS v4u*)(L + MG_P + 2 * 1024 + lane * 16) = w2; *(LAS v4u*)(L + MG_P + 3 * 1024 + lane * 16) = w3;
+    *(LAS v4u*)(L + MG_P + (2 * hf) * 1024 + lane * 16) = w0; *(LAS v4u*)(L + MG_P + (2 * hf + 1) * 1024 + lane * 16) = w1;
 }
 __device__ __forceinline__ void dec_pv(LAS unsigned char* L, const LAS unsigned char* img, int lane, int wid, float& l, f32x16& o) {
     asm volatile("" : "+v"(lane));
@@ -1126,7 +1223,7 @@
 }
 #define DEC_PRE(g, RR) do { if ((MODE & 2) && !(MODE & 16) && (g) < 2 * NST) dec_write(L + MG_NEWK, L + MG_IMG + (((g) >> 1) & 1) * MG_IMGSZ, (g), tid, RR); } while (0)
 #define DEC_POST(g, RR) do { const int j_ = (g) >> 1; \
-        if (!(MODE & 4)) {} else if ((g) & 1) { if (j_ < NST && wid == (j_ & 7)) dec_qk_softmax(L, L + MG_IMG + (j_ & 1) * MG_IMGSZ, lane, j_ == 64); } \
+        if (!(MODE & 4)) {} else if ((g) & 1) { if (j_ < NST) { const int hf_ = wid == ((2 * j_) & 7) ? 0 : (wid == ((2 * j_ + 1) & 7) ? 1 : -1); if (hf_ >= 0) dec_qk_softmax(L, L + MG_IMG + (j_ & 1) * MG_IMGSZ, lane, hf_, j_, j_ == 64); } } \
         else if (j_ >= 1 && j_ - 1 < NST) dec_pv(L, L + MG_IMG + ((j_ - 1) & 1) * MG_IMGSZ, lane, wid, ld, od); } while (0)
 template <int MODE> __device__ __forceinline__ void p5_merged_round(Frame& F, int v) {
     const int tid = tid_fresh(), lane = tid & 63, wid = F.wave, r32 = lane & 31, hi = lane >> 5;
@@ -1146,7 +1243,8 @@
         if (tid < 288) { const int key = tid / 72, c = tid % 72;
             const v2u w = c < 64 ? *(const v2u*)(WSP(bf16, WS_CKV) + ((size_t)MP + s * 4 + key) * 256 + 4 * c) : *(const v2u*)(WSP(bf16, WS_KRS) + ((size_t)s * 4 + key) * 32 + 4 * (c - 64));
             *(LAS v2u*)(L + MG_NEWK + key * 576 + 8 * c) = w; }
-        if (tid < 32) { ((LAS float*)(L + MG_MBUF))[tid] = -1e30f; ((LAS int*)(L + MG_PGS))[tid] = F.ptab()[s * 64 + split * 32 + tid]; }
+        if (tid < 4) ((LAS unsigned*)(L + MG_FLAG))[tid] = 0u;
+        if (tid < 32) { ((LAS float*)(L + MG_MBUF))[tid] = -1e30f; ((LAS float*)(L + MG_MBUF))[32 + tid] = -1e30f; ((LAS int*)(L + MG_PGS))[tid] = F.ptab()[s * 64 + split * 32 + tid]; }
         __syncthreads();
     }
     DecRegs RA, RB;
@@ -1207,7 +1305,7 @@
     float* OP = WSP(float, (MODE & 8) ? WS_X2 : WS_OPART) + ((size_t)(s * 2 + split) * 32) * 256 + wid * 32 + r32;
 #pragma unroll
     for (int r = 0; r < 16; ++r) OP[(size_t)crow(r, hi) * 256] = od[r];
-    if (wid == 0 && hi == 0) { float* ML = WSP(float, (MODE & 8) ? WS_X2 + 16 * MiB : WS_ML) + ((size_t)(s * 2 + split) * 32 + r32) * 2; ML[0] = ((const LAS float*)(L + MG_MBUF))[r32]; ML[1] = ld; }
+    if (wid == 0 && hi == 0) { float* ML = WSP(float, (MODE & 8) ? WS_X2 + 16 * MiB : WS_ML) + ((size_t)(s * 2 + split) * 32 + r32) * 2; ML[0] = ((const LAS float*)(L + MG_MBUF))[(NST & 1) * 32 + r32]; ML[1] = ld; }
     __syncthreads();
 }
 
@@ -1227,7 +1325,7 @@
 __device__ __forceinline__ void ph2(Frame& F) { pg8::Gemm g{WSP(bf16, WS_H1), WSP(bf16, WS_WIN), MT, NPROJ, 1024}; pg8::StaticOrder S; S.init(MT, NPROJ, F.G, (int)blockIdx.x);
     pg8::EpiProj E{WSP(bf16, WS_PROJ), WSP(float, WS_DTRAW)};
     pg8::gemm_phase<pg8::EpiProj, pg8::StaticOrder, true, true>(F.lds, g, S, E); }
-__device__ __forceinline__ void ph3(Frame& F) { GWDEF; const int lane = tid_fresh() & 63; for (int m = gw; m < MT; m += NGW) p3_row(F, m, lane); }
+__device__ __forceinline__ void ph3(Frame& F) { GWDEF; const int lane = tid_fresh() & 63; p3_all(F, gw, NGW, lane); }
 __device__ __forceinline__ void ph4_gemms(Frame& F) {
     { int Kk = 256; asm volatile("" : "+s"(Kk)); pg8::Gemm g{WSP(bf16, WS_CKV), WSP(bf16, WS_WKV), MP, 1024, Kk}; pg8::StaticOrder S; S.init(MP, 1024, F.G, (int)blockIdx.x);
       pg8::EpiKV E{WSP(bf16, WS_KP), WSP(bf16, WS_VP)};
@@ -1260,34 +1358,38 @@
     pg8::EpiRes E{F.xp(), F.xs(), WSP(float, WS_X1), WSP(float, WS_ADA), 2048};
     pg8::gemm_phase<pg8::EpiRes, pg8::StaticOrder, true, true>(F.lds, g, S, E);
     __syncthreads();
-    SEpiRes SE{F.xs(), WSP(float, WS_X1), WSP(float, WS_ADA), 2048};
-    sgemm_sample<4, SEpiRes>(F, WSP(bf16, WS_AMIX) + (size_t)MP * 1024, WSP(bf16, WS_WOUT), 1024, 1024, SE); }
+    SEpiUp SE{nullptr};
+    sgemm_sample<4, SEpiUp>(F, WSP(bf16, WS_AMIX) + (size_t)MP * 1024, WSP(bf16, WS_WOUT), 1024, 1024, SE, WSP(float, WS_PART)); }
 struct RowsP9 { const float* X1; const float* ada; bf16* H;
     __device__ __forceinline__ const float* x(int m) const { return X1 + (size_t)m * 1024; }
     __device__ __forceinline__ const float* sc(int m) const { return ada + (size_t)arow_of(m) * 6144 + 4096; }
     __device__ __forceinline__ const float* sh(int m) const { return ada + (size_t)arow_of(m) * 6144 + 3072; }
     __device__ __forceinline__ void* o(int m) const { return H + (size_t)m * 1024; } };
 __device__ __forceinline__ void ph9(Frame& F) { GWDEF; const int lane = tid_fresh() & 63; const RowsP9 R{WSP(float, WS_X1), WSP(float, WS_ADA), WSP(bf16, WS_H1)}; const float* g = F.g_mlp();
-    for (int m = gw; m < MT; m += 4 * NGW) { if (m + 3 * NGW < MT) norm_mod_rows4<true>(R, g, m, NGW, lane); else for (int mm = m; mm < MT; mm += NGW) norm_mod_row<true>(R.x(mm), g, R.sc(mm), R.sh(mm), R.o(mm), lane); } }
+    for (int rs = gw; rs < MS; rs += NGW) { const int m = MP + rs; const float* a = WSP(float, WS_ADA) + (size_t)arow_of(m) * 6144;
+        reduce_norm_row<true>(F.xs() + (size_t)rs * 1024, a + 2048, WSP(float, WS_PART) + (size_t)rs * 1024, (size_t)512 * 1024, WSP(float, WS_X1) + (size_t)m * 1024, g, a + 4096, a + 3072, R.o(m), lane); }
+    for (int m = gw; m < MP; m += 4 * NGW) { if (m + 3 * NGW < MP) norm_mod_rows4<true>(R, g, m, NGW, lane); else for (int mm = m; mm < MP; mm += NGW) norm_mod_row<true>(R.x(mm), g, R.sc(mm), R.sh(mm), R.o(mm), lane); } }
 __device__ __forceinline__ void ph10(Frame& F) { pg8::Gemm g{WSP(bf16, WS_H1), WSP(bf16, WS_WUP), MP, DFF, 1024}; pg8::StaticOrder S; S.init(MP, DFF, F.G, (int)blockIdx.x);
     pg8::EpiUp E{WSP(bf16, WS_U)};
     pg8::gemm_phase<pg8::EpiUp, pg8::StaticOrder, true, true>(F.lds, g, S, E);
     __syncthreads();
     SEpiUp SE{WSP(bf16, WS_U)};
-    sgemm_sample<1, SEpiUp>(F, WSP(bf16, WS_H1) + (size_t)MP * 1024, WSP(bf16, WS_WUP), DFF, 1024, SE); }
+    sgemm_sample<1, SEpiUp>(F, WSP(bf16, WS_H1) + (size_t)MP * 1024, WSP(bf16, WS_WUP), DFF, 1024, SE, nullptr); }
 __device__ __forceinline__ void ph11(Frame& F) { pg8::Gemm g{WSP(bf16, WS_U), WSP(bf16, WS_WDOWN), MP, 1024, DFF}; pg8::StaticOrder S; S.init(MP, 1024, F.G, (int)blockIdx.x);
     pg8::EpiRes E{WSP(float, WS_X1), WSP(float, WS_X1) + (size_t)MP * 1024, WSP(float, WS_X2), WSP(float, WS_ADA), 5120};
     pg8::gemm_phase<pg8::EpiRes, pg8::StaticOrder, true, true>(F.lds, g, S, E);
     __syncthreads();
-    SEpiRes SE{WSP(float, WS_X1) + (size_t)MP * 1024, WSP(float, WS_X2), WSP(float, WS_ADA), 5120};
-    sgemm_sample<4, SEpiRes>(F, WSP(bf16, WS_U) + (size_t)MP * 4096, WSP(bf16, WS_WDOWN), 1024, DFF, SE); }
+    SEpiUp SE{nullptr};
+    sgemm_sample<4, SEpiUp>(F, WSP(bf16, WS_U) + (size_t)MP * 4096, WSP(bf16, WS_WDOWN), 1024, DFF, SE, WSP(float, WS_PART)); }
 struct RowsP12 { const float* X2; const float* adaf; float* out;
     __device__ __forceinline__ const float* x(int m) const { return X2 + (size_t)m * 1024; }
     __device__ __forceinline__ const float* sc(int m) const { return adaf + (size_t)arow_of(m) * 2048 + 1024; }
     __device__ __forceinline__ const float* sh(int m) const { return adaf + (size_t)arow_of(m) * 2048; }
     __device__ __forceinline__ void* o(int m) const { return m < MP ? out + O_YP + (size_t)m * 1024 : out + O_YS + (size_t)(m - MP) * 1024; } };
 __device__ __forceinline__ void ph12(Frame& F) { GWDEF; const int lane = tid_fresh() & 63; const RowsP12 R{WSP(float, WS_X2), WSP(float, WS_ADAF), F.out}; const float* g = F.g_fin();
-    for (int m = gw; m < MT; m += 4 * NGW) { if (m + 3 * NGW < MT) norm_mod_rows4<false>(R, g, m, NGW, lane); else for (int mm = m; mm < MT; mm += NGW) norm_mod_row<false>(R.x(mm), g, R.sc(mm), R.sh(mm), R.o(mm), lane); } }
+    for (int rs = gw; rs < MS; rs += NGW) { const int m = MP + rs; const float* a = WSP(float, WS_ADA) + (size_t)arow_of(m) * 6144; const float* af = WSP(float, WS_ADAF) + (size_t)arow_of(m) * 2048;
+        reduce_norm_row<false>(WSP(float, WS_X1) + (size_t)m * 1024, a + 5120, WSP(float, WS_PART) + (size_t)rs * 1024, (size_t)512 * 1024, nullptr, g, af + 1024, af, R.o(m), lane); }
+    for (int m = gw; m < MP; m += 4 * NGW) { if (m + 3 * NGW < MP) norm_mod_rows4<false>(R, g, m, NGW, lane); else for (int mm = m; mm < MP; mm += NGW) norm_mod_row<false>(R.x(mm), g, R.sc(mm), R.sh(mm), R.o(mm), lane); } }
 
 __global__ void __launch_bounds__(NWAVES * 64, 2) hymba_fwd(Args args) {
     extern __shared__ __attribute__((aligned(16))) unsigned char lds[];
```

Result: faster. 1.320 ms (-5.6%).
